# Performance work log

Measured on AMD Instinct MI355X. Metric: run time of the kernel, lower is better.

Reference implementation:

```python
"""Two layers of a bidirectional hybrid encoder trunk (Griffin-style gated parallel token mixers).

Each layer computes:
  h = RMSNorm(x)
  one combined input projection h @ w_in, whose columns are partitioned into
    A: windowed GQA (8 q heads, 2 kv heads, |i-j| <= 128, learned per-head sink logit, QK-norm + RoPE)
    B: bidirectional order-2 Hyena (v, x1, x2 after centred width-3 depthwise convs; implicit two-sided
       long filters from an FFN over sinusoidal position features times an exponential decay window,
       applied by FFT convolution with zero padding to 2L)
    C: differential attention (4 heads, two softmax maps per head, learned lambda, QK-norm + RoPE,
       per-head RMS sub-norm, dense over all keys in 128-query blocks)
    G: three per-channel sigmoid gate logits (one D_MODEL-wide gate per branch)
  each branch projected to D_MODEL, merged as sum_i sigmoid(G_i) * branch_i, then one output projection
  x = x + merged @ w_out
  x = x + SwiGLU(RMSNorm(x))
Inputs: x (BATCH, SEQ, D_MODEL) float32 plus per-layer parameters stacked along a leading DEPTH axis.
Output: (BATCH, SEQ, D_MODEL).
"""
import math
import jax
import jax.numpy as jnp
from jax import lax

D_MODEL = 1024
BATCH = 8
SEQ = 2048
DEPTH = 2

HEAD_DIM = 64
ROPE_THETA = 10000.0
RMS_EPS = 1e-6
NEG_INF = -1e30
BLOCK = 128

A_Q_HEADS = 8
A_KV_HEADS = 2
A_GROUP = A_Q_HEADS // A_KV_HEADS
WINDOW = 128
A_Q_WIDTH = A_Q_HEADS * HEAD_DIM
A_KV_WIDTH = A_KV_HEADS * HEAD_DIM

HY_WIDTH = D_MODEL // 2
HY_ORDER = 2
HY_DIRS = 2
HY_SHORT = 3
HY_BANDS = 16
HY_POS_DIM = 1 + 2 * HY_BANDS
HY_FILTER_HIDDEN = 64
HY_DECAY_TARGET = 1e-2
HY_FAST_PCT = 0.3
HY_SLOW_PCT = 1.5

C_HEADS = 4
C_WIDTH = C_HEADS * 2 * HEAD_DIM

N_BRANCH = 3
IN_SIZES = (A_Q_WIDTH, A_KV_WIDTH, A_KV_WIDTH, (HY_ORDER + 1) * HY_WIDTH, C_WIDTH, C_WIDTH, C_WIDTH, N_BRANCH * D_MODEL)
IN_COLS = sum(IN_SIZES)
IN_SPLITS = tuple(sum(IN_SIZES[:i + 1]) for i in range(len(IN_SIZES) - 1))

D_FF = -(-8 * D_MODEL // (3 * 256)) * 256


def rms_norm(x, g):
    xf = x.astype(jnp.float32)
    y = xf * lax.rsqrt(jnp.mean(xf * xf, axis=-1, keepdims=True) + RMS_EPS)
    return (y * g.astype(jnp.float32)).astype(x.dtype)


def rope_tables(seq):
    pos = jnp.arange(seq, dtype=jnp.float32)
    inv = ROPE_THETA ** (-jnp.arange(0, HEAD_DIM, 2, dtype=jnp.float32) / HEAD_DIM)
    ang = pos[:, None] * inv[None, :]
    return jnp.cos(ang), jnp.sin(ang)


def apply_rope(x, cos, sin):
    c = cos[None, :, None, :].astype(x.dtype)
    s = sin[None, :, None, :].astype(x.dtype)
    x1, x2 = jnp.split(x, 2, axis=-1)
    return jnp.concatenate([x1 * c - x2 * s, x2 * c + x1 * s], axis=-1)


def window_attention(q, k, v, sink):
    B, S = q.shape[0], q.shape[1]
    nb = S // BLOCK
    span = BLOCK + 2 * WINDOW
    qb = q.reshape(B, nb, BLOCK, A_KV_HEADS, A_GROUP, HEAD_DIM)
    pad = ((0, 0), (WINDOW, WINDOW), (0, 0), (0, 0))
    kp = jnp.pad(k, pad)
    vp = jnp.pad(v, pad)
    idx = jnp.arange(nb)[:, None] * BLOCK + jnp.arange(span)[None, :]
    kb = kp[:, idx]
    vb = vp[:, idx]
    s = jnp.einsum('bnqhgd,bnkhd->bnhgqk', qb, kb).astype(jnp.float32) / math.sqrt(HEAD_DIM)
    q_pos = jnp.arange(nb)[:, None] * BLOCK + jnp.arange(BLOCK)[None, :]
    k_pos = idx - WINDOW
    dist = k_pos[:, None, :] - q_pos[:, :, None]
    valid = (jnp.abs(dist) <= WINDOW) & (k_pos[:, None, :] >= 0) & (k_pos[:, None, :] < S)
    s = jnp.where(valid[None, :, None, None], s, NEG_INF)
    sink_b = jnp.broadcast_to(sink.astype(jnp.float32).reshape(A_KV_HEADS, A_GROUP)[None, None, :, :, None, None], s.shape[:-1] + (1,))
    p = jax.nn.softmax(jnp.concatenate([s, sink_b], axis=-1), axis=-1)[..., :-1]
    o = jnp.einsum('bnhgqk,bnkhd->bnqhgd', p.astype(v.dtype), vb)
    return o.reshape(B, S, A_Q_HEADS * HEAD_DIM)


def diff_attention(q, k, v, lam):
    B, S = q.shape[0], q.shape[1]
    nb = S // BLOCK
    qb = q.reshape(B, nb, BLOCK, C_HEADS, 2, HEAD_DIM).transpose(1, 0, 3, 4, 2, 5)
    kt = k.transpose(0, 2, 3, 1, 4)
    vt = v.transpose(0, 2, 1, 3)

    def one_block(qblk):
        s = jnp.einsum('bhcqd,bhckd->bhcqk', qblk, kt).astype(jnp.float32) / math.sqrt(HEAD_DIM)
        p = jax.nn.softmax(s, axis=-1)
        a = p[:, :, 0] - lam * p[:, :, 1]
        return jnp.einsum('bhqk,bhkd->bhqd', a.astype(v.dtype), vt)

    o = lax.map(one_block, qb)
    return o.transpose(1, 0, 3, 2, 4).reshape(B, S, C_HEADS, 2 * HEAD_DIM)


def short_conv(u, w, b):
    L = u.shape[1]
    up = jnp.pad(u, ((0, 0), (1, 1), (0, 0)))
    return up[:, :L] * w[0] + up[:, 1:L + 1] * w[1] + up[:, 2:] * w[2] + b


def hyena_filters(L, w1, b1, f1, w2, b2, f2, w3):
    f32 = jnp.float32
    pos = jnp.arange(L, dtype=f32)
    t = pos / max(L - 1, 1)
    bands = jnp.arange(1, HY_BANDS + 1, dtype=f32)
    ang = 2.0 * math.pi * pos[:, None] * bands[None, :] / L
    z = jnp.concatenate([t[:, None], jnp.cos(ang), jnp.sin(ang)], axis=-1)
    h = jnp.sin(f1.astype(f32) * (z @ w1.astype(f32) + b1.astype(f32)))
    h = jnp.sin(f2.astype(f32) * (h @ w2.astype(f32) + b2.astype(f32)))
    h = (h @ w3.astype(f32)).reshape(L, HY_ORDER, HY_DIRS, HY_WIDTH)
    min_decay = math.log(HY_DECAY_TARGET) / HY_SLOW_PCT
    max_decay = math.log(HY_DECAY_TARGET) / HY_FAST_PCT
    deltas = jnp.abs(jnp.linspace(min_decay, max_decay, HY_WIDTH, dtype=f32))
    decay = jnp.exp(-t[:, None] * deltas[None, :])
    h = h * decay[:, None, None, :]
    fwd, bwd = h[:, :, 0], h[:, :, 1]
    c = jnp.concatenate([fwd[:1] + bwd[:1], fwd[1:], jnp.zeros_like(fwd[:1]), bwd[1:][::-1]], axis=0)
    return c * lax.rsqrt(jnp.sum(c * c, axis=0, keepdims=True) + RMS_EPS)


def fft_conv(u, cf):
    L = u.shape[1]
    U = jnp.fft.rfft(u.astype(jnp.float32), n=2 * L, axis=1)
    y = jnp.fft.irfft(U * cf[None], n=2 * L, axis=1)[:, :L]
    return y.astype(u.dtype)


def hyena_branch(u, conv_w, conv_b, w1, b1, f1, w2, b2, f2, w3, hy_d):
    L = u.shape[1]
    u = short_conv(u, conv_w, conv_b)
    v, x1, x2 = jnp.split(u, 3, axis=-1)
    cf = jnp.fft.rfft(hyena_filters(L, w1, b1, f1, w2, b2, f2, w3), axis=0)
    z = x1 * (fft_conv(v, cf[:, 0]) + hy_d[0] * v)
    z = x2 * (fft_conv(z, cf[:, 1]) + hy_d[1] * z)
    return z


def setup_inputs(seed: int = 0) -> dict:
    key = jax.random.key(seed)
    ks = jax.random.split(key, 40)

    def nrm(i, shape, scale):
        return jax.random.normal(ks[i], shape, dtype=jnp.float32) * scale

    def gain(i, shape):
        return 1.0 + nrm(i, shape, 0.05)

    L = DEPTH
    return {
        'x': nrm(0, (BATCH, SEQ, D_MODEL), 1.0),
        'norm1_g': gain(1, (L, D_MODEL)),
        'w_in': nrm(2, (L, D_MODEL, IN_COLS), D_MODEL ** -0.5),
        'sink_a': nrm(3, (L, A_Q_HEADS), 0.5),
        'qn_a': gain(4, (L, HEAD_DIM)),
        'kn_a': gain(5, (L, HEAD_DIM)),
        'conv_w': nrm(6, (L, HY_SHORT, (HY_ORDER + 1) * HY_WIDTH), 0.6),
        'conv_b': nrm(7, (L, (HY_ORDER + 1) * HY_WIDTH), 0.01),
        'filt_w1': nrm(8, (L, HY_POS_DIM, HY_FILTER_HIDDEN), HY_POS_DIM ** -0.5),
        'filt_b1': nrm(9, (L, HY_FILTER_HIDDEN), 0.1),
        'filt_f1': gain(10, (L, HY_FILTER_HIDDEN)),
        'filt_w2': nrm(11, (L, HY_FILTER_HIDDEN, HY_FILTER_HIDDEN), HY_FILTER_HIDDEN ** -0.5),
        'filt_b2': nrm(12, (L, HY_FILTER_HIDDEN), 0.1),
        'filt_f2': gain(13, (L, HY_FILTER_HIDDEN)),
        'filt_w3': nrm(14, (L, HY_FILTER_HIDDEN, HY_ORDER * HY_DIRS * HY_WIDTH), HY_FILTER_HIDDEN ** -0.5),
        'hy_d': nrm(15, (L, HY_ORDER, HY_WIDTH), 0.1),
        'qn_c': gain(16, (L, HEAD_DIM)),
        'kn_c': gain(17, (L, HEAD_DIM)),
        'lam_q1': nrm(18, (L, HEAD_DIM), 0.1),
        'lam_k1': nrm(19, (L, HEAD_DIM), 0.1),
        'lam_q2': nrm(20, (L, HEAD_DIM), 0.1),
        'lam_k2': nrm(21, (L, HEAD_DIM), 0.1),
        'subln_c': gain(22, (L, 2 * HEAD_DIM)),
        'w_oa': nrm(23, (L, A_Q_WIDTH, D_MODEL), A_Q_WIDTH ** -0.5),
        'w_ob': nrm(24, (L, HY_WIDTH, D_MODEL), HY_WIDTH ** -0.5),
        'w_oc': nrm(25, (L, C_WIDTH, D_MODEL), C_WIDTH ** -0.5),
        'w_out': nrm(26, (L, D_MODEL, D_MODEL), D_MODEL ** -0.5),
        'norm2_g': gain(27, (L, D_MODEL)),
        'ffn_w1': nrm(28, (L, D_MODEL, D_FF), D_MODEL ** -0.5),
        'ffn_w3': nrm(29, (L, D_MODEL, D_FF), D_MODEL ** -0.5),
        'ffn_w2': nrm(30, (L, D_FF, D_MODEL), D_FF ** -0.5),
    }


def reference(x, norm1_g, w_in, sink_a, qn_a, kn_a, conv_w, conv_b, filt_w1, filt_b1, filt_f1, filt_w2, filt_b2, filt_f2, filt_w3, hy_d, qn_c, kn_c, lam_q1, lam_k1, lam_q2, lam_k2, subln_c, w_oa, w_ob, w_oc, w_out, norm2_g, ffn_w1, ffn_w3, ffn_w2):
    B, S = x.shape[0], x.shape[1]
    cos, sin = rope_tables(S)
    for l in range(DEPTH):
        h = rms_norm(x, norm1_g[l])
        proj = h @ w_in[l]
        qa, ka, va, hy_in, qc, kc, vc, gate_logits = jnp.split(proj, IN_SPLITS, axis=-1)

        qa = apply_rope(rms_norm(qa.reshape(B, S, A_Q_HEADS, HEAD_DIM), qn_a[l]), cos, sin)
        ka = apply_rope(rms_norm(ka.reshape(B, S, A_KV_HEADS, HEAD_DIM), kn_a[l]), cos, sin)
        va = va.reshape(B, S, A_KV_HEADS, HEAD_DIM)
        out_a = window_attention(qa, ka, va, sink_a[l])

        out_b = hyena_branch(hy_in, conv_w[l], conv_b[l], filt_w1[l], filt_b1[l], filt_f1[l], filt_w2[l], filt_b2[l], filt_f2[l], filt_w3[l], hy_d[l])

        lambda_init = 0.8 - 0.6 * math.exp(-0.3 * l)
        lam = (jnp.exp(jnp.sum(lam_q1[l].astype(jnp.float32) * lam_k1[l].astype(jnp.float32)))
               - jnp.exp(jnp.sum(lam_q2[l].astype(jnp.float32) * lam_k2[l].astype(jnp.float32)))
               + lambda_init)
        qc = apply_rope(rms_norm(qc.reshape(B, S, 2 * C_HEADS, HEAD_DIM), qn_c[l]), cos, sin).reshape(B, S, C_HEADS, 2, HEAD_DIM)
        kc = apply_rope(rms_norm(kc.reshape(B, S, 2 * C_HEADS, HEAD_DIM), kn_c[l]), cos, sin).reshape(B, S, C_HEADS, 2, HEAD_DIM)
        vc = vc.reshape(B, S, C_HEADS, 2 * HEAD_DIM)
        out_c = diff_attention(qc, kc, vc, lam)
        out_c = (rms_norm(out_c, subln_c[l]) * (1.0 - lambda_init)).reshape(B, S, C_WIDTH)

        g = jax.nn.sigmoid(gate_logits.astype(jnp.float32)).reshape(B, S, N_BRANCH, D_MODEL).astype(x.dtype)
        merged = (g[:, :, 0] * (out_a @ w_oa[l])
                  + g[:, :, 1] * (out_b @ w_ob[l])
                  + g[:, :, 2] * (out_c @ w_oc[l]))
        x = x + merged @ w_out[l]

        h2 = rms_norm(x, norm2_g[l])
        x = x + (jax.nn.silu(h2 @ ffn_w1[l]) * (h2 @ ffn_w3[l])) @ ffn_w2[l]
    return x
```

## Files before the change

### kernel.hip

```cpp
#include <hip/hip_runtime.h>
#include <hip/hip_cooperative_groups.h>
#include <cstdint>
#include <cstdio>
namespace cg = cooperative_groups;

#define LAS __attribute__((address_space(3)))
typedef unsigned short bf16_t;
typedef short bf16x8 __attribute__((ext_vector_type(8)));
typedef short s16x4 __attribute__((ext_vector_type(4)));
typedef float f32x2 __attribute__((ext_vector_type(2)));
typedef float f32x4 __attribute__((ext_vector_type(4)));
typedef float f32x16 __attribute__((ext_vector_type(16)));
typedef unsigned u32x2 __attribute__((ext_vector_type(2)));
typedef unsigned u32x4 __attribute__((ext_vector_type(4)));
typedef __bf16 bf16x2_t __attribute__((ext_vector_type(2)));

constexpr int DM = 1024, NBATCH = 8, SEQ = 2048, MTOK = NBATCH * SEQ, DEPTH = 2;
constexpr int INC = 6912, NMAIN = 3840, DFF = 2816;
constexpr float RMS_EPS = 1e-6f;
constexpr float LOG2E = 1.4426950408889634f;
constexpr float QSCALE = 0.125f * LOG2E;
constexpr int NTHREADS = 512;
constexpr int LDS_BYTES = 147456;

constexpr size_t MiB = 1u << 20;
constexpr size_t WS_CTL = 0;
constexpr size_t CTL_ROWSSA = 0;
constexpr size_t CTL_ROWSSB = 128 * 1024;
constexpr size_t CTL_COS = 256 * 1024;
constexpr size_t CTL_SIN = 512 * 1024;
constexpr size_t CTL_LAM = 768 * 1024;
constexpr size_t CTL_TW = 768 * 1024 + 256;
constexpr size_t CTL_H2 = 1 * MiB;
constexpr size_t CTL_BAR = 2 * MiB;
constexpr size_t CTL_BAR_BYTES = 32768;
constexpr int LDS_BARST = LDS_BYTES - 64;
constexpr size_t WS_W = 4 * MiB;
constexpr size_t W_IN = WS_W;
constexpr size_t W_OA = W_IN + (size_t)INC * DM * 2;
constexpr size_t W_OUT = W_OA + 3 * (size_t)DM * 512 * 2;
constexpr size_t W_13 = W_OUT + (size_t)DM * DM * 2;
constexpr size_t W_2 = W_13 + (size_t)2 * DFF * DM * 2;
constexpr size_t WS_XB = 39 * MiB;
constexpr size_t WS_QA = 71 * MiB;
constexpr size_t WS_OB = 87 * MiB;
constexpr size_t WS_QC = 103 * MiB;
constexpr size_t WS_G = 119 * MiB;
constexpr size_t G_KA = WS_G, G_VA = WS_G + 4 * MiB, G_HY = WS_G + 8 * MiB, G_KC = WS_G + 56 * MiB, G_VC = WS_G + 72 * MiB;
constexpr size_t WS_S = 207 * MiB;
constexpr size_t WS_XB8 = 239 * MiB;
constexpr size_t CTL_FCTA = 3 * MiB + 512 * 1024;
constexpr size_t WS_ROWSSA = 2 * MiB + 512 * 1024;
constexpr size_t WS_ROWSSB = 3 * MiB;
constexpr size_t WS_END = 255 * MiB;
constexpr int CTLW_W13MAX = 4096 + 256;
constexpr int CTLW_GWMAX = 4096;
static_assert(W_2 + (size_t)DM * DFF * 2 <= WS_XB, "weights fit");

struct Params {
    const float* in[31];
    float* out;
    unsigned char* ws;
    int lo, hi, coop, pad;
};
enum { I_X = 0, I_N1G, I_WIN, I_SINK, I_QNA, I_KNA, I_CONVW, I_CONVB, I_FW1, I_FB1, I_FF1, I_FW2, I_FB2, I_FF2, I_FW3, I_HYD, I_QNC, I_KNC, I_LQ1, I_LK1, I_LQ2, I_LK2, I_SUBLN,
       I_WOA, I_WOB, I_WOC, I_WOUT, I_N2G, I_FFW1, I_FFW3, I_FFW2 };

__device__ __forceinline__ unsigned pk2(float lo, float hi) { f32x2 v = {lo, hi}; bf16x2_t b = __builtin_convertvector(v, bf16x2_t); return __builtin_bit_cast(unsigned, b); }
__device__ __forceinline__ float bf2f(unsigned short b) { return __uint_as_float(((unsigned)b) << 16); }
__device__ __forceinline__ float bflo(unsigned w) { return __uint_as_float(w << 16); }
__device__ __forceinline__ float bfhi(unsigned w) { return __uint_as_float(w & 0xffff0000u); }
__device__ __forceinline__ unsigned short f2bf(float f) { return (unsigned short)(pk2(f, 0.f) & 0xffffu); }
__device__ __forceinline__ size_t opaque_zero() { unsigned z = 0; asm volatile("" : "+s"(z)); return (size_t)z; }
__device__ __forceinline__ float wave_sum(float v) {
#pragma unroll
    for (int o = 1; o < 64; o <<= 1) v += __shfl_xor(v, o);
    return v;
}
__device__ __forceinline__ void rows_rstd8(const float* rowss, int row0, float (&rs)[8]) {
    f32x4 q[8];
#pragma unroll
    for (int k = 0; k < 8; ++k) q[k] = *(const f32x4*)(rowss + (size_t)(row0 + (k >> 2) * 128 + (k & 3) * 16) * 4);
#pragma unroll
    for (int k = 0; k < 8; ++k) rs[k] = rsqrtf(((q[k][0] + q[k][1]) + (q[k][2] + q[k][3])) * (1.f / DM) + RMS_EPS);
}
__device__ __forceinline__ void rows_rstd8_lds(LAS const float* p, int fr, float (&rs)[8]) {
    f32x4 q[8];
#pragma unroll
    for (int k = 0; k < 8; ++k) q[k] = *(LAS const f32x4*)(p + (k >> 2) * 256 + ((k & 3) * 16 + fr) * 4);
#pragma unroll
    for (int k = 0; k < 8; ++k) rs[k] = rsqrtf(((q[k][0] + q[k][1]) + (q[k][2] + q[k][3])) * (1.f / DM) + RMS_EPS);
}
__device__ __forceinline__ int crow(int r, int hi) { return (r & 3) + 8 * (r >> 2) + 4 * hi; }

namespace pg8 {
constexpr int BM = 256, BK = 64, HALF = 128, HTB = HALF * BK * 2, STAGE_BYTES = 8 * HTB, NXCD = 8, WGM = 8;
constexpr int RS_OFF = STAGE_BYTES + 4096;
__host__ __device__ __forceinline__ int lds_byte(int r, int c) { const int st = (r >> 4) * 2 + (c >> 5), rr = r & 15, cc = c & 31, ob = rr * 64 + cc * 2; return st * 1024 + (ob ^ (((ob >> 9) & 1) << 5)); }
__host__ __device__ __forceinline__ void stage_rc(int b, int& R, int& C) { const int st = b / 1024, sb = b % 1024, swz = sb ^ (((sb >> 9) & 1) << 5); R = (st >> 1) * 16 + swz / 64; C = (st & 1) * 32 + (swz % 64) / 2; }
__host__ __device__ __forceinline__ int perm32(int rho) { const int n = rho >> 4, i = rho & 15; return 8 * (i >> 2) + 4 * n + (i & 3); }

struct Unit { int pm, pn, sub, half; };
struct Gemm { const bf16_t* A; const bf16_t* Bt; int M, N, K; size_t sA, sB; };

struct StaticOrder {
    int nM, nN, nwg, G, c;
    __host__ __device__ void init(int M, int N, int G_, int c_) { nM = M / BM; nN = N / BM; nwg = nM * nN; G = G_; c = c_; }
    __host__ __device__ void map(int L, Unit& u) const {
        int wgid = L; { const int q = nwg / NXCD, r = nwg % NXCD, xcd = wgid % NXCD, off = wgid / NXCD; wgid = (xcd < r ? xcd * (q + 1) : r * (q + 1) + (xcd - r) * q) + off; }
        const int nig = WGM * nN, gid = wgid / nig, fm = gid * WGM, gsz = (nM - fm) < WGM ? (nM - fm) : WGM;
        u.pm = fm + ((wgid % nig) % gsz); u.pn = (wgid % nig) / gsz; u.sub = 0; u.half = 0;
    }
    __host__ __device__ bool next(int i, Unit& u) const {
        const long L = (long)i * G + c; if (L >= nwg) return false;
        map((int)L, u); return true;
    }
};
struct TailSplitOrder {
    StaticOrder S; int full, rem;
    __device__ __forceinline__ void init(int M, int N, int G_, int c_) { S.init(M, N, G_, c_); full = (S.nwg / G_) * G_; rem = S.nwg - full; }
    __device__ __forceinline__ bool next(int i, Unit& u) const {
        const long L = (long)i * S.G + S.c;
        if (2 * rem != S.G || L < full) return S.next(i, u);
        if (i != full / S.G) return false;
        S.map(full + (S.c >> 1), u); u.half = 1 + (S.c & 1); return true;
    }
};
struct ChainOrder3 {
    StaticOrder S;
    __device__ __forceinline__ bool next(int i, Unit& u) const { const int q = i / 3; if (!S.next(q, u)) return false; u.sub = i - 3 * q; return true; }
};

typedef f32x4 Acc[2][2][4][2];
typedef int i32x4v __attribute__((ext_vector_type(4)));

template <class Epi, class Sched, bool ALIGN_EPI, bool SP2, bool ZERO, bool HALF_OK = false, bool I8 = false>
__device__ __forceinline__ void gemm_phase(LAS unsigned char* lds, const int tid, const Gemm g, const Sched& S, Epi& E, Acc& acc) {
    const int wid = __builtin_amdgcn_readfirstlane(tid >> 6), lane = tid & 63, wr = wid >> 2, wc = wid & 3, fr = lane & 15, fq = lane >> 4;
    constexpr int ES = I8 ? 1 : 2;
    const int K = g.K, nt = K * ES / (BK * 2);
    unsigned voffA[2], voffB[2];
#pragma unroll
    for (int i = 0; i < 2; ++i) { int R, C; stage_rc(tid * 16 + i * 8192, R, C); const int Rb = Epi::PERM ? ((R & ~31) + perm32(R & 31)) : R;
        voffA[i] = (unsigned)(R * K * ES + C * 2); voffB[i] = (unsigned)(Rb * K * ES + C * 2); }
    const size_t kstep = (size_t)(BK * 2);
    const size_t hstep = (size_t)HALF * K * ES;
    const size_t tstep = 2 * hstep;
    const unsigned ldsw = (unsigned)wid * 1024u;
    const int aoff = lds_byte(wr * 64 + fr, fq * 8), boff = lds_byte(wc * 32 + fr, fq * 8);
#define PG8_SA(b, h) (((b) * 2 + (h)) * HTB)
#define PG8_SB(b, h) ((4 + (b) * 2 + (h)) * HTB)
#define PG8_STAGE(bufoff, gbase, voff) do { _Pragma("unroll") for (int _i = 0; _i < 2; ++_i) \
        __builtin_amdgcn_global_load_lds((const unsigned*)((const char*)(gbase) + (voff)[_i]), (LAS unsigned*)(lds + (bufoff) + ldsw + _i * 8192), 16, 0, 0); } while (0)
#define PG8_LDA(dst, b, h) do { _Pragma("unroll") for (int m = 0; m < 4; ++m) _Pragma("unroll") for (int k = 0; k < 2; ++k) dst[m][k] = *(const LAS bf16x8*)(lds + PG8_SA(b, h) + aoff + m * 2048 + k * 1024); } while (0)
#define PG8_LDB(dst, b, h) do { _Pragma("unroll") for (int n = 0; n < 2; ++n) _Pragma("unroll") for (int k = 0; k < 2; ++k) dst[n][k] = *(const LAS bf16x8*)(lds + PG8_SB(b, h) + boff + n * 2048 + k * 1024); } while (0)
#define PG8_MMA(ai, bj, At, Bt) do { __builtin_amdgcn_s_setprio(1); _Pragma("unroll") for (int m = 0; m < 4; ++m) _Pragma("unroll") for (int n = 0; n < 2; ++n) { \
        _Pragma("unroll") for (int k = 0; k < 2; ++k) { \
        if constexpr (I8) acc[ai][bj][m][n] = __builtin_bit_cast(f32x4, __builtin_amdgcn_mfma_i32_16x16x64_i8(__builtin_bit_cast(i32x4v, Bt[n][k]), __builtin_bit_cast(i32x4v, At[m][k]), __builtin_bit_cast(i32x4v, acc[ai][bj][m][n]), 0, 0, 0)); \
        else acc[ai][bj][m][n] = __builtin_amdgcn_mfma_f32_16x16x32_bf16(Bt[n][k], At[m][k], acc[ai][bj][m][n], 0, 0, 0); } } \
        __builtin_amdgcn_s_setprio(0); } while (0)
#define PG8_WAIT_V(n) asm volatile("s_waitcnt vmcnt(" #n ")" ::: "memory")
#define PG8_WAIT_L(n) asm volatile("s_waitcnt lgkmcnt(" #n ")" ::: "memory")
#define PG8_BAR __builtin_amdgcn_s_barrier()
#define PG8_SCHED __builtin_amdgcn_sched_barrier(0)
#define PG8_ZERO_ACC() do { _Pragma("unroll") for (int a = 0; a < 2; ++a) _Pragma("unroll") for (int b = 0; b < 2; ++b) _Pragma("unroll") for (int m = 0; m < 4; ++m) _Pragma("unroll") for (int n = 0; n < 2; ++n) acc[a][b][m][n] = (f32x4){0.f, 0.f, 0.f, 0.f}; } while (0)
#define PG8_RS_LOAD(un, par) do { if constexpr (Epi::RS_LDS) { if (wc == 0) { _Pragma("unroll") for (int _a = 0; _a < 2; ++_a) \
        __builtin_amdgcn_global_load_lds((const unsigned*)(E.rowss + (size_t)((un).pm * 256 + _a * 128 + wr * 64 + lane) * 4), (LAS unsigned*)(lds + RS_OFF + (par) * 4096 + wr * 2048 + _a * 1024), 16, 0, 0); } } } while (0)
    Unit cur, nxt; int ui = 0;
    if (!S.next(0, cur)) return;
    if (ZERO) PG8_ZERO_ACC();
    PG8_RS_LOAD(cur, 0);
    bf16x8 At[4][2], B0[2][2], B1[2][2];
    const char* cA = (const char*)g.A + (size_t)cur.sub * g.sA + (size_t)cur.pm * tstep; const char* cB = (const char*)g.Bt + (size_t)cur.sub * g.sB + (size_t)cur.pn * tstep;
    if constexpr (SP2) {
        PG8_STAGE(PG8_SB(0, 0), cB, voffB); PG8_STAGE(PG8_SB(0, 1), cB + hstep, voffB); PG8_STAGE(PG8_SA(0, 0), cA, voffA); PG8_STAGE(PG8_SA(0, 1), cA + hstep, voffA);
        if (wr == 1) PG8_BAR;
        PG8_WAIT_V(2); PG8_BAR;
        PG8_STAGE(PG8_SB(1, 0), cB + kstep, voffB); PG8_STAGE(PG8_SA(1, 0), cA + kstep, voffA); PG8_STAGE(PG8_SB(1, 1), cB + hstep + kstep, voffB);
        PG8_WAIT_V(6); PG8_BAR;
    } else {
        PG8_STAGE(PG8_SB(0, 0), cB, voffB); PG8_STAGE(PG8_SA(0, 0), cA, voffA); PG8_STAGE(PG8_SB(0, 1), cB + hstep, voffB); PG8_STAGE(PG8_SA(0, 1), cA + hstep, voffA);
        if (wr == 1) PG8_BAR;
        PG8_WAIT_V(4); PG8_BAR;
        PG8_STAGE(PG8_SB(1, 0), cB + kstep, voffB); PG8_STAGE(PG8_SA(1, 0), cA + kstep, voffA); PG8_STAGE(PG8_SB(1, 1), cB + hstep + kstep, voffB);
        PG8_WAIT_V(6); PG8_BAR;
    }
    for (;;) {
        const bool has_next = S.next(ui + 1, nxt);
        const char* nA = has_next ? (const char*)g.A + (size_t)nxt.sub * g.sA + (size_t)nxt.pm * tstep : cA; const char* nB = has_next ? (const char*)g.Bt + (size_t)nxt.sub * g.sB + (size_t)nxt.pn * tstep : cB;
        const bool do0 = !HALF_OK || cur.half != 2, do1 = !HALF_OK || cur.half != 1;
#pragma unroll 1
        for (int t = 0; t < nt; t += 2) {
            const bool last = (t == nt - 2);
            const char* a1 = cA + (size_t)(t + 1) * kstep;
            const char* a2 = last ? nA : cA + (size_t)(t + 2) * kstep; const char* b2 = last ? nB : cB + (size_t)(t + 2) * kstep;
            const char* a3 = a2 + kstep; const char* b3 = b2 + kstep;
            if constexpr (SP2) {
            PG8_LDB(B0, 0, 0); PG8_LDB(B1, 0, 1); PG8_SCHED; if (do0) PG8_LDA(At, 0, 0); PG8_STAGE(PG8_SA(1, 1), a1 + hstep, voffA);
            PG8_WAIT_V(8); PG8_WAIT_L(0); PG8_BAR; if (do0) { PG8_MMA(0, 0, At, B0); PG8_MMA(0, 1, At, B1); } PG8_BAR; PG8_SCHED;
            if (do1) PG8_LDA(At, 0, 1); PG8_STAGE(PG8_SB(0, 0), b2, voffB); PG8_STAGE(PG8_SB(0, 1), b2 + hstep, voffB); PG8_STAGE(PG8_SA(0, 0), a2, voffA);
            PG8_WAIT_V(8); PG8_WAIT_L(0); PG8_BAR; if (do1) { PG8_MMA(1, 0, At, B0); PG8_MMA(1, 1, At, B1); } PG8_BAR; PG8_SCHED;
            PG8_LDB(B0, 1, 0); PG8_LDB(B1, 1, 1); PG8_SCHED; if (do0) PG8_LDA(At, 1, 0); PG8_STAGE(PG8_SA(0, 1), a2 + hstep, voffA);
            PG8_WAIT_V(8); PG8_WAIT_L(0); PG8_BAR; if (do0) { PG8_MMA(0, 0, At, B0); PG8_MMA(0, 1, At, B1); } PG8_BAR; PG8_SCHED;
            if (do1) PG8_LDA(At, 1, 1); PG8_STAGE(PG8_SB(1, 0), b3, voffB); PG8_STAGE(PG8_SB(1, 1), b3 + hstep, voffB); PG8_STAGE(PG8_SA(1, 0), a3, voffA);
            PG8_WAIT_V(8); PG8_WAIT_L(0); PG8_BAR; if (do1) { PG8_MMA(1, 0, At, B0); PG8_MMA(1, 1, At, B1); } PG8_BAR; PG8_SCHED;
            } else {
            PG8_LDB(B0, 0, 0); PG8_SCHED; PG8_LDA(At, 0, 0); PG8_STAGE(PG8_SA(1, 1), a1 + hstep, voffA);
            PG8_WAIT_L(8); PG8_BAR; PG8_WAIT_L(0); PG8_MMA(0, 0, At, B0); PG8_BAR; PG8_SCHED;
            PG8_LDB(B1, 0, 1); PG8_STAGE(PG8_SB(0, 0), b2, voffB);
            PG8_BAR; PG8_WAIT_L(0); PG8_MMA(0, 1, At, B1); PG8_BAR;
            PG8_LDA(At, 0, 1); PG8_STAGE(PG8_SA(0, 0), a2, voffA);
            PG8_BAR; PG8_WAIT_L(0); PG8_MMA(1, 0, At, B0); PG8_BAR; PG8_SCHED;
            PG8_STAGE(PG8_SB(0, 1), b2 + hstep, voffB);
            PG8_WAIT_V(6); PG8_BAR; PG8_MMA(1, 1, At, B1); PG8_BAR;
            PG8_LDB(B0, 1, 0); PG8_SCHED; PG8_LDA(At, 1, 0); PG8_STAGE(PG8_SA(0, 1), a2 + hstep, voffA);
            PG8_WAIT_L(8); PG8_BAR; PG8_WAIT_L(0); PG8_MMA(0, 0, At, B0); PG8_BAR; PG8_SCHED;
            PG8_LDB(B1, 1, 1); PG8_STAGE(PG8_SB(1, 0), b3, voffB);
            PG8_BAR; PG8_WAIT_L(0); PG8_MMA(0, 1, At, B1); PG8_BAR;
            PG8_LDA(At, 1, 1); PG8_STAGE(PG8_SA(1, 0), a3, voffA);
            PG8_BAR; PG8_WAIT_L(0); PG8_MMA(1, 0, At, B0); PG8_BAR; PG8_SCHED;
            PG8_STAGE(PG8_SB(1, 1), b3 + hstep, voffB);
            PG8_WAIT_V(6); PG8_BAR; PG8_MMA(1, 1, At, B1); PG8_BAR;
            }
        }
        if constexpr (ALIGN_EPI) { if (wr == 0) PG8_BAR; }
        if constexpr (Epi::RS_LDS) E.rsl = (LAS const float*)(lds + RS_OFF + (ui & 1) * 4096 + wr * 2048);
        const bool keep = E(acc, cur, wr, wc, fr, fq);
        if (!has_next) break;
        if (!keep) PG8_ZERO_ACC();
        cur = nxt; cA = nA; cB = nB; ++ui;
        PG8_RS_LOAD(cur, ui & 1);
        if constexpr (ALIGN_EPI) { if (wr == 1) PG8_BAR; }
    }
    PG8_WAIT_V(0);
    if constexpr (!ALIGN_EPI) { if (wr == 0) PG8_BAR; }
    PG8_BAR;
#undef PG8_SA
#undef PG8_SB
#undef PG8_STAGE
#undef PG8_LDA
#undef PG8_LDB
#undef PG8_MMA
#undef PG8_WAIT_V
#undef PG8_WAIT_L
#undef PG8_BAR
#undef PG8_SCHED
#undef PG8_ZERO_ACC
#undef PG8_RS_LOAD
}
}

struct EpiInProj {
    static constexpr bool PERM = true, RS_LDS = true;
    LAS const float* rsl;
    const float* rowss; const unsigned* csT; const unsigned* gp;
    bf16_t *QA, *KA, *VA, *QC, *KC, *VC, *HY;
    __device__ __forceinline__ bool operator()(pg8::Acc& acc, const pg8::Unit& u, int wr, int wc, int fr, int fq) const {
        const int g = 4 * u.pn + wc;
        int kind, ld, hd, gty = 0; bf16_t* dst;
        if (g < 8)       { kind = 2; dst = QA; ld = 512; hd = g; gty = 0; }
        else if (g < 10) { kind = 1; dst = KA; ld = 128; hd = g - 8; gty = 1; }
        else if (g < 12) { kind = 0; dst = VA; ld = 128; hd = g - 10; }
        else if (g < 20) { kind = 2; dst = QC; ld = 512; hd = g - 12; gty = 2; }
        else if (g < 28) { kind = 1; dst = KC; ld = 512; hd = g - 20; gty = 3; }
        else if (g < 36) { kind = 0; dst = VC; ld = 512; hd = g - 28; }
        else             { kind = 0; dst = HY; ld = 1536; hd = g - 36; }
        const int col0 = 64 * hd + 8 * fq;
        const float qs = (kind == 2) ? QSCALE : 1.f;
        float rs8[8]; rows_rstd8_lds(rsl, fr, rs8);
        const int rowb = u.pm * 256 + wr * 64 + fr;
        if (kind == 0) {
#pragma unroll
            for (int ai = 0; ai < 2; ++ai)
#pragma unroll
                for (int m = 0; m < 4; ++m) {
                    const int row = rowb + ai * 128 + m * 16;
                    const float rstd = rs8[ai * 4 + m];
                    const f32x4 a0 = acc[ai][0][m][0] * rstd, a1 = acc[ai][0][m][1] * rstd, b0 = acc[ai][1][m][0] * rstd, b1 = acc[ai][1][m][1] * rstd;
                    u32x4 wa, wb;
                    wa.x = pk2(a0[0], a0[1]); wa.y = pk2(a0[2], a0[3]); wa.z = pk2(a1[0], a1[1]); wa.w = pk2(a1[2], a1[3]);
                    wb.x = pk2(b0[0], b0[1]); wb.y = pk2(b0[2], b0[3]); wb.z = pk2(b1[0], b1[1]); wb.w = pk2(b1[2], b1[3]);
                    if (g >= 36) {
                        bf16_t* rp = dst + ((size_t)(8 * hd + fq) * MTOK + row) * 8;
                        *(u32x4*)rp = wa; *(u32x4*)(rp + (size_t)4 * MTOK * 8) = wb;
                    } else {
                        bf16_t* rp = dst + (size_t)row * ld + col0;
                        *(u32x4*)rp = wa; *(u32x4*)(rp + 32) = wb;
                    }
                }
        } else {
            const u32x4 gq0 = *(const u32x4*)(gp + gty * 32 + 8 * fq), gq1 = *(const u32x4*)(gp + gty * 32 + 8 * fq + 4);
            u32x4 cs[2][2];
            { const unsigned* cp = csT + (rowb & (SEQ - 1)) * 32 + 8 * fq; cs[0][0] = *(const u32x4*)cp; cs[0][1] = *(const u32x4*)(cp + 4); }
#pragma unroll
            for (int it = 0; it < 8; ++it) {
                const int ai = it >> 2, m = it & 3;
                const int row = rowb + ai * 128 + m * 16;
                if (it + 1 < 8) { const int nrow = rowb + ((it + 1) >> 2) * 128 + ((it + 1) & 3) * 16; const unsigned* cp = csT + (nrow & (SEQ - 1)) * 32 + 8 * fq;
                    cs[(it + 1) & 1][0] = *(const u32x4*)cp; cs[(it + 1) & 1][1] = *(const u32x4*)(cp + 4); }
                const float rstd = rs8[it];
                float ss = 0.f;
#pragma unroll
                for (int n = 0; n < 2; ++n)
#pragma unroll
                    for (int i = 0; i < 4; ++i) { const float x = acc[ai][0][m][n][i], y = acc[ai][1][m][n][i]; ss += x * x + y * y; }
                ss += __shfl_xor(ss, 16); ss += __shfl_xor(ss, 32);
                const float f = rstd * rsqrtf(ss * rstd * rstd * (1.f / 64.f) + RMS_EPS) * qs;
                u32x4 wa, wb;
#pragma unroll
                for (int n = 0; n < 2; ++n) {
                    const u32x4 gq = n ? gq1 : gq0, cq = cs[it & 1][n];
                    float ra[4], rb[4];
#pragma unroll
                    for (int i = 0; i < 4; ++i) {
                        const float ga = (float)__builtin_bit_cast(_Float16, (unsigned short)(gq[i] & 0xffffu)), gb = (float)__builtin_bit_cast(_Float16, (unsigned short)(gq[i] >> 16));
                        const float c = (float)__builtin_bit_cast(_Float16, (unsigned short)(cq[i] & 0xffffu)), sn = (float)__builtin_bit_cast(_Float16, (unsigned short)(cq[i] >> 16));
                        const float x = acc[ai][0][m][n][i] * (f * ga), y = acc[ai][1][m][n][i] * (f * gb);
                        ra[i] = x * c - y * sn; rb[i] = y * c + x * sn;
                    }
                    if (n == 0) { wa.x = pk2(ra[0], ra[1]); wa.y = pk2(ra[2], ra[3]); wb.x = pk2(rb[0], rb[1]); wb.y = pk2(rb[2], rb[3]); }
                    else        { wa.z = pk2(ra[0], ra[1]); wa.w = pk2(ra[2], ra[3]); wb.z = pk2(rb[0], rb[1]); wb.w = pk2(rb[2], rb[3]); }
                }
                bf16_t* rp = dst + (size_t)row * ld + col0;
                *(u32x4*)rp = wa; *(u32x4*)(rp + 32) = wb;
                asm volatile("" ::: "memory");
            }
        }
        return false;
    }
};

#ifndef MERGE_PD
#define MERGE_PD 2
#endif
__device__ __forceinline__ unsigned gate_q(float a) {
    const float t = __builtin_amdgcn_fmed3f(__builtin_fmaf(__builtin_amdgcn_exp2f(a), 1.f / 255.f, 1.f / 255.f), 0.f, 1.f);
    return __builtin_bit_cast(unsigned, __builtin_amdgcn_rcpf(t) + 8388608.f);
}
__device__ __forceinline__ unsigned pack_b0(unsigned u0, unsigned u1, unsigned u2, unsigned u3) {
    return __builtin_amdgcn_perm(__builtin_amdgcn_perm(u3, u2, 0x0c0c0400u), __builtin_amdgcn_perm(u1, u0, 0x0c0c0400u), 0x05040100u);
}
struct EpiGate {
    static constexpr bool PERM = true, RS_LDS = true;
    LAS const float* rsl;
    int tid; const float* rowss; float wk; u32x4* scr0;
    __device__ __forceinline__ bool operator()(pg8::Acc& acc, const pg8::Unit& u, int wr, int wc, int fr, int fq) const {
        u32x4* scr = scr0 + ((size_t)(u.pm * 4 + u.pn) * 3 + u.sub) * 8 * 512 + tid;
        float rs8[8];
#pragma unroll
        for (int k = 0; k < 8; ++k) rs8[k] = rsl[(k >> 2) * 256 + ((k & 3) * 16 + fr) * 4];
#pragma unroll
        for (int ai = 0; ai < 2; ++ai)
#pragma unroll
            for (int m = 0; m < 4; ++m) {
                const float rs = rs8[ai * 4 + m] * (-LOG2E * wk);
                unsigned pw[4];
#pragma unroll
                for (int bj = 0; bj < 2; ++bj) {
                    const pg8::i32x4v i0 = __builtin_bit_cast(pg8::i32x4v, acc[ai][bj][m][0]), i1 = __builtin_bit_cast(pg8::i32x4v, acc[ai][bj][m][1]);
                    const f32x4 v0 = {(float)i0[0], (float)i0[1], (float)i0[2], (float)i0[3]}, v1 = {(float)i1[0], (float)i1[1], (float)i1[2], (float)i1[3]};
                    pw[bj * 2] = pack_b0(gate_q(v0[0] * rs), gate_q(v0[1] * rs), gate_q(v0[2] * rs), gate_q(v0[3] * rs));
                    pw[bj * 2 + 1] = pack_b0(gate_q(v1[0] * rs), gate_q(v1[1] * rs), gate_q(v1[2] * rs), gate_q(v1[3] * rs));
                }
                u32x4 w; w.x = pw[0]; w.y = pw[1]; w.z = pw[2]; w.w = pw[3];
                scr[(size_t)(ai * 4 + m) * 512] = w;
            }
        return false;
    }
};
__device__ __forceinline__ float ub(unsigned w, int k) { return (float)((w >> (8 * k)) & 0xffu); }
struct EpiMerge {
    static constexpr bool PERM = true, RS_LDS = false;
    static constexpr int PD = MERGE_PD;
    int tid; const u32x4* scr0; bf16_t* merged;
    __device__ __forceinline__ bool operator()(pg8::Acc& acc, const pg8::Unit& u, int wr, int wc, int fr, int fq) const {
        const int sub = u.sub;
        const u32x4* sa_p = scr0 + ((size_t)(u.pm * 4 + u.pn) * 3 + sub) * 8 * 512 + tid;
        u32x4 wa[8], wb[8];
#pragma unroll
        for (int it = 0; it < PD; ++it) { wa[it] = sa_p[(size_t)it * 512]; if (sub < 2) wb[it] = sa_p[(size_t)(8 + it) * 512]; }
#pragma unroll
        for (int it = 0; it < 8; ++it) {
            const int ai = it >> 2, m = it & 3;
            const int row = u.pm * 256 + ai * 128 + wr * 64 + m * 16 + fr;
            if (it + PD < 8) { wa[it + PD] = sa_p[(size_t)(it + PD) * 512]; if (sub < 2) wb[it + PD] = sa_p[(size_t)(8 + it + PD) * 512]; }
#pragma unroll
            for (int bj = 0; bj < 2; ++bj) {
                f32x4& v0 = acc[ai][bj][m][0]; f32x4& v1 = acc[ai][bj][m][1];
                const unsigned a0 = bj ? wa[it].z : wa[it].x, a1 = bj ? wa[it].w : wa[it].y;
                if (sub < 2) {
                    const unsigned b0 = bj ? wb[it].z : wb[it].x, b1 = bj ? wb[it].w : wb[it].y;
#pragma unroll
                    for (int i = 0; i < 4; ++i) { v0[i] *= ub(a0, i) * __builtin_amdgcn_rcpf(ub(b0, i)); v1[i] *= ub(a1, i) * __builtin_amdgcn_rcpf(ub(b1, i)); }
                } else {
                    constexpr float C = 1.f / 255.f;
                    u32x4 w; w.x = pk2(v0[0] * (ub(a0, 0) * C), v0[1] * (ub(a0, 1) * C)); w.y = pk2(v0[2] * (ub(a0, 2) * C), v0[3] * (ub(a0, 3) * C));
                    w.z = pk2(v1[0] * (ub(a1, 0) * C), v1[1] * (ub(a1, 1) * C)); w.w = pk2(v1[2] * (ub(a1, 2) * C), v1[3] * (ub(a1, 3) * C));
                    *(u32x4*)(merged + (size_t)row * DM + u.pn * 256 + bj * 128 + wc * 32 + 8 * fq) = w;
                }
            }
            asm volatile("" ::: "memory");
        }
        return sub < 2;
    }
};

template <bool FINAL> struct EpiResid {
    static constexpr bool PERM = true, RS_LDS = false;
    bf16_t* xb; float* xout; float* rowss; bool dry; LAS float* red; int tid;
    __device__ __forceinline__ bool operator()(pg8::Acc& acc, const pg8::Unit& u, int wr, int wc, int fr, int fq) const {
        if (dry) return false;
#pragma unroll
        for (int ai = 0; ai < 2; ++ai)
#pragma unroll
            for (int m = 0; m < 4; ++m) {
                const int row = u.pm * 256 + ai * 128 + wr * 64 + m * 16 + fr;
                float ss = 0.f;
#pragma unroll
                for (int bj = 0; bj < 2; ++bj) {
                    const size_t off = (size_t)row * DM + u.pn * 256 + bj * 128 + wc * 32 + 8 * fq;
                    const u32x4 xo = *(const u32x4*)(xb + off);
                    const f32x4 a0 = acc[ai][bj][m][0], a1 = acc[ai][bj][m][1];
                    float xn[8] = {bflo(xo.x) + a0[0], bfhi(xo.x) + a0[1], bflo(xo.y) + a0[2], bfhi(xo.y) + a0[3], bflo(xo.z) + a1[0], bfhi(xo.z) + a1[1], bflo(xo.w) + a1[2], bfhi(xo.w) + a1[3]};
                    if (FINAL) {
                        *(f32x4*)(xout + off) = (f32x4){xn[0], xn[1], xn[2], xn[3]}; *(f32x4*)(xout + off + 4) = (f32x4){xn[4], xn[5], xn[6], xn[7]};
                    } else {
                        u32x4 w; w.x = pk2(xn[0], xn[1]); w.y = pk2(xn[2], xn[3]); w.z = pk2(xn[4], xn[5]); w.w = pk2(xn[6], xn[7]);
                        *(u32x4*)(xb + off) = w;
                        const float r[8] = {bflo(w.x), bfhi(w.x), bflo(w.y), bfhi(w.y), bflo(w.z), bfhi(w.z), bflo(w.w), bfhi(w.w)};
#pragma unroll
                        for (int i = 0; i < 8; ++i) ss += r[i] * r[i];
                    }
                }
                if (!FINAL) { ss += __shfl_xor(ss, 16); ss += __shfl_xor(ss, 32); if (fq == 0) red[(ai * 128 + wr * 64 + m * 16 + fr) * 4 + wc] = ss; }
            }
        if (!FINAL) {
            asm volatile("s_waitcnt lgkmcnt(0)" ::: "memory"); __builtin_amdgcn_s_barrier(); asm volatile("" ::: "memory");
            if (tid < 256) { const f32x4 p = *(const LAS f32x4*)(red + tid * 4); rowss[(size_t)(u.pm * 256 + tid) * 4 + u.pn] = (p[0] + p[1]) + (p[2] + p[3]); }
            asm volatile("s_waitcnt lgkmcnt(0)" ::: "memory"); __builtin_amdgcn_s_barrier(); asm volatile("" ::: "memory");
        }
        return false;
    }
};

struct EpiSwiGLU {
    static constexpr bool PERM = true, RS_LDS = true;
    LAS const float* rsl;
    const float* rowss; float wk; bf16_t* act; bool dry;
    __device__ __forceinline__ bool operator()(pg8::Acc& acc, const pg8::Unit& u, int wr, int wc, int fr, int fq) const {
        if (dry) return false;
        float rs8[8];
#pragma unroll
        for (int k = 0; k < 8; ++k) rs8[k] = rsl[(k >> 2) * 256 + ((k & 3) * 16 + fr) * 4] * wk;
#pragma unroll
        for (int ai = 0; ai < 2; ++ai) {
            if (u.half == 2 - ai) continue;
#pragma unroll
            for (int m = 0; m < 4; ++m) {
                const int row = u.pm * 256 + ai * 128 + wr * 64 + m * 16 + fr;
                const float rstd = rs8[ai * 4 + m];
                float o[8];
#pragma unroll
                for (int n = 0; n < 2; ++n) {
                    const pg8::i32x4v ia = __builtin_bit_cast(pg8::i32x4v, acc[ai][0][m][n]), ib = __builtin_bit_cast(pg8::i32x4v, acc[ai][1][m][n]);
#pragma unroll
                    for (int i = 0; i < 4; ++i) {
                        const float a = (float)ia[i] * rstd, b = (float)ib[i] * rstd;
                        o[4 * n + i] = a * __builtin_amdgcn_rcpf(1.f + __builtin_amdgcn_exp2f(-a * LOG2E)) * b;
                    }
                }
                u32x4 w; w.x = pk2(o[0], o[1]); w.y = pk2(o[2], o[3]); w.z = pk2(o[4], o[5]); w.w = pk2(o[6], o[7]);
                *(u32x4*)(act + (size_t)row * DFF + u.pn * 128 + wc * 32 + 8 * fq) = w;
            }
        }
        return false;
    }
};

#define XB_TMO      128
#define XB_XCNT(j)  (256  + 64 * (j))
#define XB_XSUB(j)  (1280 + 64 * (j))
#define XB_XGEN(j)  (2304 + 64 * (j))
#define XB_TOP      3328
#define XB_TOPGEN   3392
#define XCD_BAR_WORDS 3456
#define XB_SPIN_CAP (1u << 18)
__device__ __forceinline__ unsigned xb_ld(unsigned* p)              { return __hip_atomic_load(p, __ATOMIC_RELAXED, __HIP_MEMORY_SCOPE_AGENT); }
__device__ __forceinline__ unsigned xb_add(unsigned* p, unsigned v) { return __hip_atomic_fetch_add(p, v, __ATOMIC_RELAXED, __HIP_MEMORY_SCOPE_AGENT); }
__device__ __forceinline__ unsigned xb_xcc_id() { return (unsigned)__builtin_amdgcn_s_getreg((3 << 11) | 20) & 0xFu; }
#define XB_SPIN(cond, bar) do { unsigned _sp = 0; while (cond) { __builtin_amdgcn_s_sleep(1); \
    if ((++_sp & 255u) == 0u) { if (xb_ld(&(bar)[XB_TMO])) break; if (_sp > XB_SPIN_CAP) { atomicAdd(&(bar)[XB_TMO], 1u); break; } } } } while (0)
struct XcdBarrier { unsigned* bar; unsigned x; volatile LAS unsigned* st; };
__device__ __forceinline__ XcdBarrier xcd_barrier_post(unsigned* bar, volatile LAS unsigned* st) {
    XcdBarrier b; b.bar = bar; b.x = xb_xcc_id(); b.st = st;
    if (threadIdx.x == 0) (void)xb_add(&bar[XB_XCNT(b.x)], 1u);
    return b;
}
__device__ __forceinline__ void xcd_barrier_complete(unsigned* bar, unsigned x, unsigned& nloc, unsigned& nx) {
    const unsigned G = gridDim.x * gridDim.y * gridDim.z;
    unsigned sum, cnt, mine, sp = 0u;
    for (;;) {
        sum = 0u; cnt = 0u; mine = 0u;
#pragma unroll
        for (unsigned j = 0; j < 16; ++j) { const unsigned c = xb_ld(&bar[XB_XCNT(j)]); sum += c; cnt += (c > 0u) ? 1u : 0u; mine = (j == x) ? c : mine; }
        if (sum == G) break;
        __builtin_amdgcn_s_sleep(1);
        if ((++sp & 255u) == 0u) { if (xb_ld(&bar[XB_TMO])) break; if (sp > XB_SPIN_CAP) { atomicAdd(&bar[XB_TMO], 1u); break; } }
    }
    nloc = mine > 0u ? mine : 1u; nx = cnt > 0u ? cnt : 1u;
}
__device__ __forceinline__ void xcd_barrier(const XcdBarrier& b) {
    asm volatile("s_waitcnt vmcnt(0)" ::: "memory");
    __syncthreads();
    if (threadIdx.x == 0) {
        unsigned* bar = b.bar;
        __builtin_amdgcn_s_waitcnt(0);
        unsigned nloc = b.st[0], nx = b.st[1];
        if (nloc == 0u) { xcd_barrier_complete(bar, b.x, nloc, nx); b.st[0] = nloc; b.st[1] = nx; }
        const unsigned old = xb_add(&bar[XB_XSUB(b.x)], 1u);
        const unsigned gen = old / nloc;
        if (old + 1u == (gen + 1u) * nloc) {
            __builtin_amdgcn_fence(__ATOMIC_RELEASE, "agent");
            asm volatile("s_waitcnt vmcnt(0)" ::: "memory");
            const unsigned og = xb_add(&bar[XB_TOP], 1u);
            const unsigned tg = og / nx;
            if (og + 1u == (tg + 1u) * nx) xb_add(&bar[XB_TOPGEN], 1u);
            else XB_SPIN(xb_ld(&bar[XB_TOPGEN]) == tg, bar);
            __builtin_amdgcn_fence(__ATOMIC_ACQUIRE, "agent");
            xb_add(&bar[XB_XGEN(b.x)], 1u);
            asm volatile("s_waitcnt vmcnt(0)" ::: "memory");
        } else {
            XB_SPIN(xb_ld(&bar[XB_XGEN(b.x)]) == gen, bar);
            __builtin_amdgcn_fence(__ATOMIC_ACQUIRE, "agent");
            asm volatile("s_waitcnt vmcnt(0)" ::: "memory");
        }
    }
    __syncthreads();
}

struct Frame {
    LAS unsigned char* lds;
    int tid, lane, wave, G, bid;
    bool dry;
    const Params* P;
};

template <bool WANTMAX = false>
__device__ __forceinline__ float transpose_item(const float* W, int N, int k0, int n0, bf16_t* WT, int K, int drow_lo, int drow_hi, const float* gain, LAS float* scr, int lane) {
    float mx = 0.f;
#pragma unroll
    for (int h = 0; h < 2; ++h) {
        f32x4 v[8];
#pragma unroll
        for (int i = 0; i < 8; ++i) { const int kk = 4 * (8 * h + i) + (lane >> 4); v[i] = __builtin_nontemporal_load((const f32x4*)(W + (size_t)(k0 + kk) * N + n0 + 4 * (lane & 15))); }
#pragma unroll
        for (int i = 0; i < 8; ++i) { const int kk = 4 * (8 * h + i) + (lane >> 4); f32x4 w = v[i]; if (gain) w = w * gain[k0 + kk];
            if (WANTMAX) mx = fmaxf(mx, fmaxf(fmaxf(fabsf(w[0]), fabsf(w[1])), fmaxf(fabsf(w[2]), fabsf(w[3]))));
            LAS float* d = scr + kk * 65 + 4 * (lane & 15); d[0] = w[0]; d[1] = w[1]; d[2] = w[2]; d[3] = w[3]; }
    }
    asm volatile("s_waitcnt lgkmcnt(0)" ::: "memory");
    const int c = lane & 7;
#pragma unroll
    for (int j = 0; j < 8; ++j) { const int n = (lane >> 3) + 8 * j; const LAS float* s = scr + (8 * c) * 65 + n;
        u32x4 o; o.x = pk2(s[0 * 65], s[1 * 65]); o.y = pk2(s[2 * 65], s[3 * 65]); o.z = pk2(s[4 * 65], s[5 * 65]); o.w = pk2(s[6 * 65], s[7 * 65]);
        const int drow = (n < 32) ? drow_lo + n : drow_hi + n - 32;
        *(u32x4*)(WT + (size_t)drow * K + k0 + 8 * c) = o; }
    asm volatile("s_waitcnt lgkmcnt(0)" ::: "memory");
    return mx;
}
__device__ __forceinline__ unsigned q8(float t) { return __builtin_bit_cast(unsigned, __builtin_amdgcn_fmed3f(t, -127.f, 127.f) + 12582912.f); }
__device__ __forceinline__ float absmax_item(const float* W, int N, int k0, int n0, const float* gain, int lane) {
    float mx = 0.f;
#pragma unroll
    for (int h = 0; h < 2; ++h) {
        f32x4 v[8];
#pragma unroll
        for (int i = 0; i < 8; ++i) { const int kk = 4 * (8 * h + i) + (lane >> 4); v[i] = *(const f32x4*)(W + (size_t)(k0 + kk) * N + n0 + 4 * (lane & 15)); }
#pragma unroll
        for (int i = 0; i < 8; ++i) { const int kk = 4 * (8 * h + i) + (lane >> 4); const float g = fabsf(gain[k0 + kk]);
            mx = fmaxf(mx, g * fmaxf(fmaxf(fabsf(v[i][0]), fabsf(v[i][1])), fmaxf(fabsf(v[i][2]), fabsf(v[i][3])))); }
    }
#pragma unroll
    for (int o = 32; o > 0; o >>= 1) mx = fmaxf(mx, __shfl_xor(mx, o));
    return mx;
}
__device__ __forceinline__ void transpose_item_i8(const float* W, int N, int k0, int n0, unsigned char* WT8, int K, int drow0, const float* gain, float scale, LAS float* scr, int lane) {
#pragma unroll
    for (int h = 0; h < 2; ++h) {
        f32x4 v[8];
#pragma unroll
        for (int i = 0; i < 8; ++i) { const int kk = 4 * (8 * h + i) + (lane >> 4); v[i] = __builtin_nontemporal_load((const f32x4*)(W + (size_t)(k0 + kk) * N + n0 + 4 * (lane & 15))); }
#pragma unroll
        for (int i = 0; i < 8; ++i) { const int kk = 4 * (8 * h + i) + (lane >> 4); const f32x4 w = v[i] * (gain[k0 + kk] * scale);
            LAS float* d = scr + kk * 65 + 4 * (lane & 15); d[0] = w[0]; d[1] = w[1]; d[2] = w[2]; d[3] = w[3]; }
    }
    asm volatile("s_waitcnt lgkmcnt(0)" ::: "memory");
    const int c = lane & 7;
#pragma unroll
    for (int j = 0; j < 8; ++j) { const int n = (lane >> 3) + 8 * j; const LAS float* s = scr + (8 * c) * 65 + n;
        const unsigned lo = pack_b0(q8(s[0 * 65]), q8(s[1 * 65]), q8(s[2 * 65]), q8(s[3 * 65])), hi = pack_b0(q8(s[4 * 65]), q8(s[5 * 65]), q8(s[6 * 65]), q8(s[7 * 65]));
        *(u32x2*)(WT8 + (size_t)(drow0 + n) * K + k0 + 8 * c) = (u32x2){lo, hi}; }
    asm volatile("s_waitcnt lgkmcnt(0)" ::: "memory");
}
__device__ __forceinline__ int inproj_base(int g) {
    if (g < 8) return 64 * g;
    if (g < 10) return 512 + 64 * (g - 8);
    if (g < 12) return 640 + 64 * (g - 10);
    if (g < 20) return 2304 + 64 * (g - 12);
    if (g < 28) return 2816 + 64 * (g - 20);
    if (g < 36) return 3328 + 64 * (g - 28);
    return 768 + 64 * (g - 36);
}
__device__ __forceinline__ void p0_weights(const Frame& F, int l) {
    const Params& P = *F.P;
    LAS float* scr = (LAS float*)(F.lds + F.wave * 16640);
    const int gw = F.bid * 8 + F.wave, NGW = F.G * 8;
    unsigned char* ws = P.ws + opaque_zero();
    const float* w_in = P.in[I_WIN] + (size_t)l * DM * INC;
    const float* n1g = P.in[I_N1G] + l * DM; const float* n2g = P.in[I_N2G] + l * DM;
    constexpr int N1 = 60 * 16, N2 = 48 * 16, N3 = 3 * 128, N4 = 256, N5 = 2 * 44 * 16, N6 = 44 * 16;
    constexpr int NIT = N1 + N2 + N3 + N4 + N5 + N6;
    for (int it = gw; it < NIT; it += NGW) {
        int r = it;
        if (r < N1) { const int g = r / 16, kb = r % 16; const int d0 = 256 * (g >> 2) + 32 * (g & 3);
            transpose_item(w_in, INC, 64 * kb, inproj_base(g), (bf16_t*)(ws + W_IN), DM, d0, d0 + 128, n1g, scr, F.lane); continue; }
        r -= N1;
        if (r < N2) { const int cb = r / 16, kb = r % 16;
            const float mx = absmax_item(w_in, INC, 64 * kb, NMAIN + 64 * cb, n1g, F.lane);
            if (F.lane == 0) atomicMax((unsigned*)(ws + CTL_BAR) + CTLW_GWMAX + 16 * l, __builtin_bit_cast(unsigned, mx)); continue; }
        r -= N2;
        if (r < N3) { const int w = r / 128, q = r % 128, cb = q / 8, kb = q % 8;
            const float* src = P.in[I_WOA + w] + (size_t)l * 512 * DM;
            transpose_item(src, DM, 64 * kb, 64 * cb, (bf16_t*)(ws + W_OA) + (size_t)w * DM * 512, 512, 64 * cb, 64 * cb + 32, nullptr, scr, F.lane); continue; }
        r -= N3;
        if (r < N4) { const int cb = r / 16, kb = r % 16;
            transpose_item(P.in[I_WOUT] + (size_t)l * DM * DM, DM, 64 * kb, 64 * cb, (bf16_t*)(ws + W_OUT), DM, 64 * cb, 64 * cb + 32, nullptr, scr, F.lane); continue; }
        r -= N4;
        if (r < N5) { const int which = r / (44 * 16), q = r % (44 * 16), cb = q / 16, kb = q % 16; const int c = 64 * cb;
            const float* src = P.in[which ? I_FFW3 : I_FFW1] + (size_t)l * DM * DFF; const int d0 = 256 * (c >> 7) + 128 * which + (c & 127);
            float mx = transpose_item<true>(src, DFF, 64 * kb, c, (bf16_t*)(ws + W_13), DM, d0, d0 + 32, n2g, scr, F.lane);
#pragma unroll
            for (int o = 32; o > 0; o >>= 1) mx = fmaxf(mx, __shfl_xor(mx, o));
            if (F.lane == 0) atomicMax((unsigned*)(ws + CTL_BAR) + CTLW_W13MAX + 16 * l, __builtin_bit_cast(unsigned, mx)); continue; }
        r -= N5;
        { const int cb = r / 44, kb = r % 44;
            transpose_item(P.in[I_FFW2] + (size_t)l * DFF * DM, DM, 64 * kb, 64 * cb, (bf16_t*)(ws + W_2), DFF, 64 * cb, 64 * cb + 32, nullptr, scr, F.lane); }
    }
}
__device__ __forceinline__ void p0_misc(const Frame& F) {
    const Params& P = *F.P;
    unsigned char* ws = P.ws + opaque_zero();
    const int gw = F.bid * 8 + F.wave, NGW = F.G * 8, lane = F.lane;
    const int gt = F.bid * NTHREADS + F.tid, NGT = F.G * NTHREADS;
    float* rowssA = (float*)(ws + WS_ROWSSA);
    const float* x = P.in[I_X]; bf16_t* xb = (bf16_t*)(ws + WS_XB);
    for (int m = gw; m < MTOK; m += NGW) {
        const f32x4* xr = (const f32x4*)(x + (size_t)m * DM) + lane;
        float s = 0.f; f32x4 v[4];
#pragma unroll
        for (int j = 0; j < 4; ++j) { v[j] = __builtin_nontemporal_load(xr + 64 * j); s += v[j][0] * v[j][0] + v[j][1] * v[j][1] + v[j][2] * v[j][2] + v[j][3] * v[j][3]; }
        s = wave_sum(s);
        u32x2* o = (u32x2*)(xb + (size_t)m * DM) + lane;
#pragma unroll
        for (int j = 0; j < 4; ++j) { u32x2 w; w.x = pk2(v[j][0], v[j][1]); w.y = pk2(v[j][2], v[j][3]); o[64 * j] = w; }
        if (lane < 4) rowssA[(size_t)m * 4 + lane] = (lane == 0) ? s : 0.f;
    }
    unsigned* csT = (unsigned*)(ws + CTL_COS);
    for (int i = gt; i < SEQ * 32; i += NGT) { const int pos = i >> 5, k = i & 31;
        const double inv = exp(-(double)k / 32.0 * log(10000.0)); const double ang = (double)pos * inv;
        const _Float16 ch = (_Float16)(float)cos(ang), sh = (_Float16)(float)sin(ang);
        csT[i] = (unsigned)__builtin_bit_cast(unsigned short, ch) | ((unsigned)__builtin_bit_cast(unsigned short, sh) << 16); }
    f32x2* tw = (f32x2*)(ws + CTL_TW);
    for (int i = gt; i < 2048; i += NGT) { float s, c; sincospif(-(float)i * (1.f / 2048.f), &s, &c); tw[i] = (f32x2){c, s}; }
    { unsigned* gp = (unsigned*)(ws + CTL_SIN);
      for (int i = gt; i < DEPTH * 4 * 32; i += NGT) { const int l = i >> 7, ty = (i >> 5) & 3, d = i & 31;
          const float* gsrc = P.in[ty == 0 ? I_QNA : (ty == 1 ? I_KNA : (ty == 2 ? I_QNC : I_KNC))] + l * 64;
          const _Float16 lo = (_Float16)gsrc[d], hi = (_Float16)gsrc[d + 32];
          gp[i] = (unsigned)__builtin_bit_cast(unsigned short, lo) | ((unsigned)__builtin_bit_cast(unsigned short, hi) << 16); } }
    if (gt < DEPTH) { const int l = gt; float a = 0.f, b = 0.f;
        for (int i = 0; i < 64; ++i) { a += P.in[I_LQ1][l * 64 + i] * P.in[I_LK1][l * 64 + i]; b += P.in[I_LQ2][l * 64 + i] * P.in[I_LK2][l * 64 + i]; }
        const float li = 0.8f - 0.6f * expf(-0.3f * (float)l);
        ((float*)(ws + CTL_LAM))[l] = expf(a) - expf(b) + li; }
    float* H2 = (float*)(ws + CTL_H2);
    for (int it = gw; it < DEPTH * SEQ; it += NGW) {
        const int l = it / SEQ, t = it % SEQ;
        const float* w1 = P.in[I_FW1] + l * 33 * 64; const float* w2 = P.in[I_FW2] + l * 64 * 64;
        const int band = (lane & 15) + 1; const int ph = (t * band) & 2047;
        float sv, cv; sincospif((float)ph * (1.f / 1024.f), &sv, &cv);
        float pre = P.in[I_FB1][l * 64 + lane] + ((float)t / (float)(SEQ - 1)) * w1[lane];
#pragma unroll
        for (int k = 0; k < 16; ++k) { pre += __shfl(cv, k) * w1[(1 + k) * 64 + lane]; pre += __shfl(sv, k) * w1[(17 + k) * 64 + lane]; }
        const float h1 = sinf(P.in[I_FF1][l * 64 + lane] * pre);
        float pre2 = P.in[I_FB2][l * 64 + lane];
        for (int j = 0; j < 64; ++j) pre2 += __shfl(h1, j) * w2[j * 64 + lane];
        ((bf16_t*)H2)[(size_t)it * 64 + lane] = f2bf(sinf(P.in[I_FF2][l * 64 + lane] * pre2));
    }
}

__device__ __forceinline__ f32x2 cmul(f32x2 a, f32x2 b) { return (f32x2){a.x * b.x - a.y * b.y, a.x * b.y + a.y * b.x}; }
__device__ __forceinline__ f32x2 cmulc(f32x2 a, f32x2 b) { return (f32x2){a.x * b.x + a.y * b.y, a.y * b.x - a.x * b.y}; }
__device__ __forceinline__ f32x2 mul_mi(f32x2 a) { return (f32x2){a.y, -a.x}; }
__device__ __forceinline__ f32x2 mul_pi(f32x2 a) { return (f32x2){-a.y, a.x}; }
constexpr float RS2 = 0.70710678118654752f;
__device__ __forceinline__ int pidx(int i) { return i + (i >> 3); }
struct Tw3 { f32x2 w1, w2, w3; };
struct TwF { f32x2 w1, s1, w2, s2, w3, s3; };
struct TwI { f32x2 c1, t1, c2, t2, c3, t3; };
__device__ __forceinline__ f32x2 cm2(f32x2 a, f32x2 w, f32x2 s) { const f32x2 t = (f32x2){a.x, a.x} * w; return __builtin_elementwise_fma((f32x2){a.y, a.y}, s, t); }
__device__ __forceinline__ TwF tw_fwd(const Tw3& t) { return TwF{t.w1, (f32x2){-t.w1.y, t.w1.x}, t.w2, (f32x2){-t.w2.y, t.w2.x}, t.w3, (f32x2){-t.w3.y, t.w3.x}}; }
__device__ __forceinline__ TwI tw_inv(const Tw3& t) { return TwI{(f32x2){t.w1.x, -t.w1.y}, (f32x2){t.w1.y, t.w1.x}, (f32x2){t.w2.x, -t.w2.y}, (f32x2){t.w2.y, t.w2.x}, (f32x2){t.w3.x, -t.w3.y}, (f32x2){t.w3.y, t.w3.x}}; }
template <bool UNIT> __device__ __forceinline__ void r8_fwd(f32x2 (&v)[8], const TwF& T) {
    {
        f32x2 d0 = v[0] - v[4], d1 = v[1] - v[5], d2 = v[2] - v[6], d3 = v[3] - v[7];
        v[0] = v[0] + v[4]; v[1] = v[1] + v[5]; v[2] = v[2] + v[6]; v[3] = v[3] + v[7];
        d1 = (f32x2){(d1.x + d1.y) * RS2, (d1.y - d1.x) * RS2};
        d2 = mul_mi(d2);
        d3 = (f32x2){(d3.y - d3.x) * RS2, -(d3.x + d3.y) * RS2};
        if (UNIT) { v[4] = d0; v[5] = d1; v[6] = d2; v[7] = d3; }
        else { v[4] = cm2(d0, T.w1, T.s1); v[5] = cm2(d1, T.w1, T.s1); v[6] = cm2(d2, T.w1, T.s1); v[7] = cm2(d3, T.w1, T.s1); }
    }
#pragma unroll
    for (int q = 0; q < 8; q += 4) {
        const f32x2 d0 = v[q] - v[q + 2], d1 = mul_mi(v[q + 1] - v[q + 3]);
        v[q] = v[q] + v[q + 2]; v[q + 1] = v[q + 1] + v[q + 3];
        if (UNIT) { v[q + 2] = d0; v[q + 3] = d1; } else { v[q + 2] = cm2(d0, T.w2, T.s2); v[q + 3] = cm2(d1, T.w2, T.s2); }
    }
#pragma unroll
    for (int q = 0; q < 8; q += 2) { const f32x2 d = v[q] - v[q + 1]; v[q] = v[q] + v[q + 1]; v[q + 1] = UNIT ? d : cm2(d, T.w3, T.s3); }
}
template <bool UNIT> __device__ __forceinline__ void r8_inv(f32x2 (&v)[8], const TwI& T) {
#pragma unroll
    for (int q = 0; q < 8; q += 2) { const f32x2 b = UNIT ? v[q + 1] : cm2(v[q + 1], T.c3, T.t3), a = v[q]; v[q] = a + b; v[q + 1] = a - b; }
#pragma unroll
    for (int q = 0; q < 8; q += 4) {
        const f32x2 b0 = UNIT ? v[q + 2] : cm2(v[q + 2], T.c2, T.t2), b1 = mul_pi(UNIT ? v[q + 3] : cm2(v[q + 3], T.c2, T.t2)), a0 = v[q], a1 = v[q + 1];
        v[q] = a0 + b0; v[q + 2] = a0 - b0; v[q + 1] = a1 + b1; v[q + 3] = a1 - b1;
    }
    {
        const f32x2 b0 = UNIT ? v[4] : cm2(v[4], T.c1, T.t1); f32x2 b1 = UNIT ? v[5] : cm2(v[5], T.c1, T.t1); const f32x2 b2 = mul_pi(UNIT ? v[6] : cm2(v[6], T.c1, T.t1)); f32x2 b3 = UNIT ? v[7] : cm2(v[7], T.c1, T.t1);
        b1 = (f32x2){(b1.x - b1.y) * RS2, (b1.x + b1.y) * RS2};
        b3 = (f32x2){-(b3.x + b3.y) * RS2, (b3.x - b3.y) * RS2};
        const f32x2 a0 = v[0], a1 = v[1], a2 = v[2], a3 = v[3];
        v[0] = a0 + b0; v[4] = a0 - b0; v[1] = a1 + b1; v[5] = a1 - b1; v[2] = a2 + b2; v[6] = a2 - b2; v[3] = a3 + b3; v[7] = a3 - b3;
    }
}
__device__ __forceinline__ void wave_lds_sync() { asm volatile("s_waitcnt lgkmcnt(0)" ::: "memory"); }
struct FftTw { Tw3 w512, w64, w8; };
__device__ __forceinline__ Tw3 tw3_make(int e) {
    Tw3 t; float s, c;
    sincospif(-(float)e * (1.f / 2048.f), &s, &c); t.w1 = (f32x2){c, s};
    sincospif(-(float)(2 * e) * (1.f / 2048.f), &s, &c); t.w2 = (f32x2){c, s};
    sincospif(-(float)(4 * e) * (1.f / 2048.f), &s, &c); t.w3 = (f32x2){c, s};
    return t;
}
__device__ __forceinline__ FftTw fft_twiddles(int tid) { FftTw t; t.w512 = tw3_make(tid); t.w64 = tw3_make(8 * (tid & 63)); t.w8 = tw3_make(64 * (tid & 7)); return t; }
template <int SP> __device__ __forceinline__ int fft_base(int tid) { return (tid / SP) * 8 * SP + (tid & (SP - 1)); }
template <int SP> __device__ __forceinline__ void fft_ld(const LAS f32x2* X, int tid, f32x2 (&v)[8]) {
    const int base = fft_base<SP>(tid);
#pragma unroll
    for (int j = 0; j < 8; ++j) v[j] = X[pidx(base + j * SP)];
}
template <int SP> __device__ __forceinline__ void fft_st(LAS f32x2* X, int tid, const f32x2 (&v)[8]) {
    const int base = fft_base<SP>(tid);
#pragma unroll
    for (int j = 0; j < 8; ++j) X[pidx(base + j * SP)] = v[j];
}
template <int SP> __device__ __forceinline__ void fft_pass_fwd(LAS f32x2* X, int tid, const Tw3& w) { const TwF T = tw_fwd(w); f32x2 v[8]; fft_ld<SP>(X, tid, v); r8_fwd<false>(v, T); fft_st<SP>(X, tid, v); }
template <int SP> __device__ __forceinline__ void fft_pass_inv(LAS f32x2* X, int tid, const Tw3& w) { const TwI T = tw_inv(w); f32x2 v[8]; fft_ld<SP>(X, tid, v); r8_inv<false>(v, T); fft_st<SP>(X, tid, v); }

constexpr int HY_STG = 0, HY_STG_BYTES = 2 * 2050 * 16, HY_X = 65664, HY_X_BYTES = 4608 * 8, HY_RED = HY_X + HY_X_BYTES;
static_assert(HY_STG_BYTES <= HY_X && HY_X + 2 * HY_X_BYTES <= LDS_BARST, "hyena lds");

constexpr int HM_RS = 192, HM_PLANE = 32 * HM_RS, HM_STG = 0, HM_STG_BYTES = 16 * HM_PLANE;
constexpr int HM_FT = HM_STG_BYTES, HM_FRS = 136, HM_FTBL = 64 * HM_FRS;
constexpr int HM_WT = HM_FT + 3 * HM_FTBL, HM_END = HM_WT + 4096 * 4;
static_assert(HM_END + 128 <= LDS_BARST, "hyena mfma lds");
__device__ __forceinline__ bf16x8 hm_ld_tr(const LAS unsigned char* p) {
    const s16x4 lo4 = __builtin_amdgcn_ds_read_tr16_b64_v4i16((LAS s16x4*)p);
    const s16x4 hi4 = __builtin_amdgcn_ds_read_tr16_b64_v4i16((LAS s16x4*)(p + 4 * HM_RS));
    return (bf16x8){lo4[0], lo4[1], lo4[2], lo4[3], hi4[0], hi4[1], hi4[2], hi4[3]};
}
__device__ __forceinline__ bf16x8 hm_ld2(const LAS unsigned char* p, int off2) {
    const u32x2 a = *(const LAS u32x2*)p, b = *(const LAS u32x2*)(p + off2);
    return __builtin_bit_cast(bf16x8, (u32x4){a.x, a.y, b.x, b.y});
}
__device__ __forceinline__ bf16x8 hm_pack(const f32x16& t, int s) {
    u32x4 w; w.x = pk2(t[8 * s + 0], t[8 * s + 1]); w.y = pk2(t[8 * s + 2], t[8 * s + 3]); w.z = pk2(t[8 * s + 4], t[8 * s + 5]); w.w = pk2(t[8 * s + 6], t[8 * s + 7]);
    return __builtin_bit_cast(bf16x8, w);
}
#define HM_MFMA(a, b, c) __builtin_amdgcn_mfma_f32_32x32x16_bf16(a, b, c, 0, 0, 0)
struct HmF3 { bf16x8 r, i, n; };
__device__ __forceinline__ HmF3 hm_ldf(const LAS unsigned char* fp, int off2) { HmF3 f; f.r = hm_ld2(fp, off2); f.i = hm_ld2(fp + HM_FTBL, off2); f.n = hm_ld2(fp + 2 * HM_FTBL, off2); return f; }
__device__ __forceinline__ void hm_conv_wave(LAS unsigned char* lds, int lane, int ch, const f32x2* H) {
    const int r32 = lane & 31, h = lane >> 5;
    LAS unsigned char* PR = lds + HM_STG + (ch * 2) * HM_PLANE; LAS unsigned char* PI = PR + HM_PLANE;
    const LAS unsigned char* FT = lds + HM_FT; const LAS unsigned* WT = (const LAS unsigned*)(lds + HM_WT);
    f32x16 xr[2], xi[2];
#pragma unroll
    for (int nt = 0; nt < 2; ++nt)
#pragma unroll
        for (int r = 0; r < 16; ++r) { xr[nt][r] = 0.f; xi[nt][r] = 0.f; }
    const int trow0 = 8 * h + ((lane & 15) >> 2), tcol0 = 16 * ((lane >> 4) & 1) + 4 * (lane & 3);
#pragma unroll 1
    for (int c1 = 0; c1 < 2; ++c1) {
        const int k1 = 32 * c1 + r32;
        bf16x8 yrB[4], yiB[4];
        {
            const LAS unsigned char* fb = FT + k1 * HM_FRS + 8 * h * 2;
            bf16x8 aR = hm_ld_tr(PR + trow0 * HM_RS + tcol0 * 2), aI = hm_ld_tr(PI + trow0 * HM_RS + tcol0 * 2);
            HmF3 f = hm_ldf(fb, 8);
#pragma unroll
            for (int rt = 0; rt < 2; ++rt) {
                f32x16 yr, yi;
#pragma unroll
                for (int r = 0; r < 16; ++r) { yr[r] = 0.f; yi[r] = 0.f; }
#pragma unroll
                for (int ks = 0; ks < 2; ++ks) {
                    const int g = 2 * rt + ks;
                    bf16x8 aRn = aR, aIn = aI; HmF3 fn = f;
                    if (g + 1 < 4) { const int rt2 = (g + 1) >> 1, ks2 = (g + 1) & 1;
                        aRn = hm_ld_tr(PR + (16 * ks2 + trow0) * HM_RS + (32 * rt2 + tcol0) * 2); aIn = hm_ld_tr(PI + (16 * ks2 + trow0) * HM_RS + (32 * rt2 + tcol0) * 2);
                        fn = hm_ldf(fb + 16 * ks2 * 2, 8); }
                    yr = HM_MFMA(aR, f.r, yr); yr = HM_MFMA(aI, f.n, yr);
                    yi = HM_MFMA(aR, f.i, yi); yi = HM_MFMA(aI, f.r, yi);
                    asm volatile("" ::: "memory");
                    aR = aRn; aI = aIn; f = fn;
                }
#pragma unroll
                for (int r = 0; r < 16; ++r) {
                    const int n2 = 32 * rt + (r & 3) + 8 * (r >> 2) + 4 * h;
                    const unsigned w = WT[k1 * n2];
                    const float wr = (float)__builtin_bit_cast(_Float16, (unsigned short)(w & 0xffffu)), wi = (float)__builtin_bit_cast(_Float16, (unsigned short)(w >> 16));
                    const float a = yr[r], b = yi[r];
                    yr[r] = a * wr - b * wi; yi[r] = a * wi + b * wr;
                }
#pragma unroll
                for (int s = 0; s < 2; ++s) { yrB[2 * rt + s] = hm_pack(yr, s); yiB[2 * rt + s] = hm_pack(yi, s); }
            }
        }
        bf16x8 zrA[4], ziA[4];
#pragma unroll
        for (int kt = 0; kt < 2; ++kt) {
            f32x16 zr, zi;
#pragma unroll
            for (int r = 0; r < 16; ++r) { zr[r] = 0.f; zi[r] = 0.f; }
            f32x2 hv[16];
#pragma unroll
            for (int r = 0; r < 16; ++r) hv[r] = H[(32 * kt + (r & 3) + 8 * (r >> 2) + 4 * h) * 64 + k1];
            const LAS unsigned char* fb = FT + (32 * kt + r32) * HM_FRS + 4 * h * 2;
            HmF3 f = hm_ldf(fb, 16);
#pragma unroll
            for (int q = 0; q < 4; ++q) {
                HmF3 fn = f; if (q + 1 < 4) fn = hm_ldf(fb + 16 * (q + 1) * 2, 16);
                zr = HM_MFMA(f.r, yrB[q], zr); zr = HM_MFMA(f.n, yiB[q], zr);
                zi = HM_MFMA(f.i, yrB[q], zi); zi = HM_MFMA(f.r, yiB[q], zi);
                asm volatile("" ::: "memory");
                f = fn;
            }
#pragma unroll
            for (int r = 0; r < 16; ++r) {
                const float a = zr[r], b = zi[r];
                zr[r] = a * hv[r].x - b * hv[r].y; zi[r] = a * hv[r].y + b * hv[r].x;
            }
#pragma unroll
            for (int s = 0; s < 2; ++s) { zrA[2 * kt + s] = hm_pack(zr, s); ziA[2 * kt + s] = hm_pack(zi, s); }
        }
#pragma unroll
        for (int nt = 0; nt < 2; ++nt) {
            const int n2 = 32 * nt + r32;
            f32x16 vr, vi;
#pragma unroll
            for (int r = 0; r < 16; ++r) { vr[r] = 0.f; vi[r] = 0.f; }
            const LAS unsigned char* fb = FT + n2 * HM_FRS + 4 * h * 2;
            HmF3 f = hm_ldf(fb, 16);
#pragma unroll
            for (int q = 0; q < 4; ++q) {
                HmF3 fn = f; if (q + 1 < 4) fn = hm_ldf(fb + 16 * (q + 1) * 2, 16);
                vr = HM_MFMA(zrA[q], f.r, vr); vr = HM_MFMA(ziA[q], f.i, vr);
                vi = HM_MFMA(ziA[q], f.r, vi); vi = HM_MFMA(zrA[q], f.n, vi);
                asm volatile("" ::: "memory");
                f = fn;
            }
            const LAS unsigned char* f4 = FT + r32 * HM_FRS + (32 * c1 + 4 * h) * 2;
            HmF3 g0 = hm_ldf(f4, 16), g1 = hm_ldf(f4 + 16 * 2, 16);
#pragma unroll
            for (int r = 0; r < 16; ++r) {
                const int kk = 32 * c1 + (r & 3) + 8 * (r >> 2) + 4 * h;
                const unsigned w = WT[kk * n2];
                const float wr = (float)__builtin_bit_cast(_Float16, (unsigned short)(w & 0xffffu)), wi = (float)__builtin_bit_cast(_Float16, (unsigned short)(w >> 16));
                const float a = vr[r], b = vi[r];
                vr[r] = a * wr + b * wi; vi[r] = b * wr - a * wi;
            }
            {
                const bf16x8 vrB = hm_pack(vr, 0), viB = hm_pack(vi, 0);
                xr[nt] = HM_MFMA(g0.r, vrB, xr[nt]); xr[nt] = HM_MFMA(g0.i, viB, xr[nt]);
                xi[nt] = HM_MFMA(g0.r, viB, xi[nt]); xi[nt] = HM_MFMA(g0.n, vrB, xi[nt]);
            }
            {
                const bf16x8 vrB = hm_pack(vr, 1), viB = hm_pack(vi, 1);
                xr[nt] = HM_MFMA(g1.r, vrB, xr[nt]); xr[nt] = HM_MFMA(g1.i, viB, xr[nt]);
                xi[nt] = HM_MFMA(g1.r, viB, xi[nt]); xi[nt] = HM_MFMA(g1.n, vrB, xi[nt]);
            }
            asm volatile("" ::: "memory");
        }
    }
    asm volatile("s_waitcnt lgkmcnt(0)" ::: "memory");
#pragma unroll
    for (int nt = 0; nt < 2; ++nt)
#pragma unroll
        for (int r = 0; r < 16; ++r) {
            const int n1 = (r & 3) + 8 * (r >> 2) + 4 * h, off = n1 * HM_RS + (32 * nt + r32) * 2;
            *(LAS unsigned short*)(PR + off) = f2bf(xr[nt][r]); *(LAS unsigned short*)(PI + off) = f2bf(xi[nt][r]);
        }
}
__device__ __forceinline__ void hm_init_tables(LAS unsigned char* lds, int tid) {
    for (int i = tid; i < 4096; i += NTHREADS) {
        const int a = i >> 6, b = i & 63; float s, c; sincospif(-(float)((a * b) & 63) * (1.f / 32.f), &s, &c);
        LAS unsigned short* fp = (LAS unsigned short*)(lds + HM_FT + a * HM_FRS + b * 2);
        fp[0] = f2bf(c); fp[HM_FTBL / 2] = f2bf(s); fp[HM_FTBL] = f2bf(-s);
        float s2, c2; sincospif(-(float)i * (1.f / 2048.f), &s2, &c2);
        const _Float16 ch_ = (_Float16)c2, sh_ = (_Float16)s2;
        ((LAS unsigned*)(lds + HM_WT))[i] = (unsigned)__builtin_bit_cast(unsigned short, ch_) | ((unsigned)__builtin_bit_cast(unsigned short, sh_) << 16);
    }
}
__device__ __forceinline__ void hm_spec_wave(const LAS unsigned char* lds, int lane, int cc, int c1, float scale, float dd, f32x2* dst) {
    const int r32 = lane & 31, h = lane >> 5, k1 = 32 * c1 + r32;
    const LAS unsigned char* PR = lds + HM_STG + cc * (64 * HM_RS);
    const LAS unsigned char* FT = lds + HM_FT; const LAS unsigned* WT = (const LAS unsigned*)(lds + HM_WT);
    const int trow0 = 8 * h + ((lane & 15) >> 2), tcol0 = 16 * ((lane >> 4) & 1) + 4 * (lane & 3);
    bf16x8 yrB[4], yiB[4];
#pragma unroll
    for (int rt = 0; rt < 2; ++rt) {
        f32x16 yr, yi;
#pragma unroll
        for (int r = 0; r < 16; ++r) { yr[r] = 0.f; yi[r] = 0.f; }
#pragma unroll
        for (int ks = 0; ks < 4; ++ks) {
            const bf16x8 aR = hm_ld_tr(PR + (16 * ks + trow0) * HM_RS + (32 * rt + tcol0) * 2);
            const LAS unsigned char* fp = FT + k1 * HM_FRS + (16 * ks + 8 * h) * 2;
            const bf16x8 bFr = hm_ld2(fp, 8), bFi = hm_ld2(fp + HM_FTBL, 8);
            yr = HM_MFMA(aR, bFr, yr); yi = HM_MFMA(aR, bFi, yi);
            asm volatile("" ::: "memory");
        }
#pragma unroll
        for (int r = 0; r < 16; ++r) {
            const int n2 = 32 * rt + (r & 3) + 8 * (r >> 2) + 4 * h;
            const unsigned w = WT[k1 * n2];
            const float wr = (float)__builtin_bit_cast(_Float16, (unsigned short)(w & 0xffffu)), wi = (float)__builtin_bit_cast(_Float16, (unsigned short)(w >> 16));
            const float a = yr[r], b = yi[r];
            yr[r] = a * wr - b * wi; yi[r] = a * wi + b * wr;
        }
#pragma unroll
        for (int s = 0; s < 2; ++s) { yrB[2 * rt + s] = hm_pack(yr, s); yiB[2 * rt + s] = hm_pack(yi, s); }
    }
#pragma unroll
    for (int kt = 0; kt < 2; ++kt) {
        f32x16 zr, zi;
#pragma unroll
        for (int r = 0; r < 16; ++r) { zr[r] = 0.f; zi[r] = 0.f; }
#pragma unroll
        for (int q = 0; q < 4; ++q) {
            const HmF3 f = hm_ldf(FT + (32 * kt + r32) * HM_FRS + (16 * q + 4 * h) * 2, 16);
            zr = HM_MFMA(f.r, yrB[q], zr); zr = HM_MFMA(f.n, yiB[q], zr);
            zi = HM_MFMA(f.i, yrB[q], zi); zi = HM_MFMA(f.r, yiB[q], zi);
            asm volatile("" ::: "memory");
        }
#pragma unroll
        for (int r = 0; r < 16; ++r) {
            const int k2 = 32 * kt + (r & 3) + 8 * (r >> 2) + 4 * h;
            dst[k2 * 64 + k1] = (f32x2){zr[r] * scale + dd, zi[r] * scale};
        }
    }
}
constexpr int HM_W3L = HM_END + 128;
static_assert(HM_W3L + 32 * HM_FRS <= LDS_BARST, "spectra lds");
__device__ __forceinline__ void spectra_phase(const Frame& F, int l) {
    const Params& P = *F.P; unsigned char* ws = P.ws + opaque_zero(); const int tid = F.tid, lane = F.lane, r32 = lane & 31, h = lane >> 5;
    LAS unsigned char* lds = F.lds; LAS float* red = (LAS float*)(lds + HM_END);
    hm_init_tables(lds, tid);
    const bf16_t* H2B = (const bf16_t*)(ws + CTL_H2) + (size_t)l * SEQ * 64;
    const float* w3 = P.in[I_FW3] + (size_t)l * 64 * 2048;
    f32x2* spec = (f32x2*)(ws + WS_S);
    const float min_decay = logf(0.01f) / 1.5f, max_decay = logf(0.01f) / 0.3f;
    for (int it = F.bid; it < 256; it += F.G) {
        const int o = it >> 7, c0 = (it & 127) * 4;
        { const int row = tid >> 6, j = tid & 63;
          *(LAS unsigned short*)(lds + HM_W3L + row * HM_FRS + j * 2) = f2bf(w3[(size_t)j * 2048 + (o * 2 + (row >> 2)) * 512 + c0 + (row & 3)]);
#pragma unroll
          for (int k = 0; k < 3; ++k) { const int e = tid + 512 * k; *(LAS unsigned short*)(lds + HM_W3L + (8 + (e >> 6)) * HM_FRS + (e & 63) * 2) = 0; } }
        __syncthreads();
        bf16x8 wA[4];
#pragma unroll
        for (int ks = 0; ks < 4; ++ks) wA[ks] = hm_ld2(lds + HM_W3L + r32 * HM_FRS + (16 * ks + 8 * h) * 2, 8);
        float dl[4];
#pragma unroll
        for (int cc = 0; cc < 4; ++cc) dl[cc] = fabsf(min_decay + (max_decay - min_decay) * ((float)(c0 + cc) / 511.f));
        float ss[4] = {0.f, 0.f, 0.f, 0.f};
#pragma unroll 2
        for (int tt = F.wave; tt < 64; tt += 8) {
            const int t = 32 * tt + r32;
            const bf16_t* hp = H2B + (size_t)t * 64 + 8 * h;
            f32x16 d;
#pragma unroll
            for (int r = 0; r < 16; ++r) d[r] = 0.f;
            bf16x8 hb[4];
#pragma unroll
            for (int ks = 0; ks < 4; ++ks) hb[ks] = *(const bf16x8*)(hp + 16 * ks);
#pragma unroll
            for (int ks = 0; ks < 4; ++ks) d = HM_MFMA(wA[ks], hb[ks], d);
            const float tn = (float)t / (float)(SEQ - 1);
#pragma unroll
            for (int cc = 0; cc < 4; ++cc) {
                float v = d[cc] * expf(-tn * dl[cc]);
                const float other = __shfl_xor(v, 32);
                LAS unsigned char* PR = lds + HM_STG + cc * (64 * HM_RS);
                int n;
                if (t == 0) { if (h == 0) { v += other; n = 0; } else { v = 0.f; n = 2048; } }
                else n = h ? 4096 - t : t;
                *(LAS unsigned short*)(PR + (n >> 6) * HM_RS + (n & 63) * 2) = f2bf(v);
                ss[cc] += v * v;
            }
        }
#pragma unroll
        for (int cc = 0; cc < 4; ++cc) ss[cc] = wave_sum(ss[cc]);
        if (lane == 0) *(LAS f32x4*)(red + F.wave * 4) = (f32x4){ss[0], ss[1], ss[2], ss[3]};
        __syncthreads();
        {
            const int cc = F.wave & 3, c = c0 + cc;
            float tot = 0.f;
#pragma unroll
            for (int w = 0; w < 8; ++w) tot += red[w * 4 + cc];
            const float scale = rsqrtf(tot + RMS_EPS) * (1.f / 4096.f);
            const float dd = P.in[I_HYD][(l * 2 + o) * 512 + c] * (1.f / 4096.f);
            hm_spec_wave(lds, lane, cc, F.wave >> 2, scale, dd, spec + (size_t)(o * 512 + c) * 4096);
        }
        __syncthreads();
    }
}

__device__ __forceinline__ int hm_addr(int ch, int pl, int t) { return ((ch * 2 + pl) * 32 + (t >> 6)) * HM_RS + (t & 63) * 2; }
template <int MODE> __device__ __forceinline__ void hm_elem_pass(const Frame& F, LAS unsigned char* lds, const bf16_t* HY, int b0, int coff, const float* cw, const float* cb, bf16_t* outp, int c0) {
    const int tid = F.tid, b = tid >> 8, t0 = (tid & 255) * 8;
    const bf16_t* rp = HY + ((size_t)(coff >> 3) * MTOK + (size_t)(b0 + b) * SEQ + t0) * 8;
    u32x4 x[10];
    const u32x4 z4 = {0u, 0u, 0u, 0u};
    x[0] = (t0 > 0) ? *(const u32x4*)(rp - 8) : z4;
#pragma unroll
    for (int i = 0; i < 8; ++i) x[1 + i] = *(const u32x4*)(rp + 8 * i);
    x[9] = (t0 + 8 < SEQ) ? *(const u32x4*)(rp + 64) : z4;
    u32x4 res[8];
#pragma unroll
    for (int kp = 0; kp < 4; ++kp) {
        const float wl0 = cw[coff + 2 * kp], wl1 = cw[1536 + coff + 2 * kp], wl2 = cw[2 * 1536 + coff + 2 * kp], bl = cb[coff + 2 * kp];
        const float wh0 = cw[coff + 2 * kp + 1], wh1 = cw[1536 + coff + 2 * kp + 1], wh2 = cw[2 * 1536 + coff + 2 * kp + 1], bh = cb[coff + 2 * kp + 1];
        float lo[8], hi[8];
#pragma unroll
        for (int i = 0; i < 8; ++i) {
            lo[i] = bflo(x[i][kp]) * wl0 + bflo(x[i + 1][kp]) * wl1 + bflo(x[i + 2][kp]) * wl2 + bl;
            hi[i] = bfhi(x[i][kp]) * wh0 + bfhi(x[i + 1][kp]) * wh1 + bfhi(x[i + 2][kp]) * wh2 + bh;
        }
        if (MODE != 0) {
            const u32x4 pl = *(const LAS u32x4*)(lds + HM_STG + hm_addr(2 * kp, b, t0)), ph = *(const LAS u32x4*)(lds + HM_STG + hm_addr(2 * kp + 1, b, t0));
#pragma unroll
            for (int i = 0; i < 4; ++i) { lo[2 * i] *= bflo(pl[i]); lo[2 * i + 1] *= bfhi(pl[i]); hi[2 * i] *= bflo(ph[i]); hi[2 * i + 1] *= bfhi(ph[i]); }
        }
        res[2 * kp] = (u32x4){pk2(lo[0], lo[1]), pk2(lo[2], lo[3]), pk2(lo[4], lo[5]), pk2(lo[6], lo[7])};
        res[2 * kp + 1] = (u32x4){pk2(hi[0], hi[1]), pk2(hi[2], hi[3]), pk2(hi[4], hi[5]), pk2(hi[6], hi[7])};
    }
    if (MODE == 2) {
#pragma unroll
        for (int i = 0; i < 8; ++i) {
            u32x4 w;
#pragma unroll
            for (int kp = 0; kp < 4; ++kp) {
                const unsigned a = res[2 * kp][i >> 1], c = res[2 * kp + 1][i >> 1];
                w[kp] = (i & 1) ? ((a >> 16) | (c & 0xffff0000u)) : ((a & 0xffffu) | (c << 16));
            }
            *(u32x4*)(outp + ((size_t)(b0 + b) * SEQ + t0 + i) * 512 + c0) = w;
        }
    } else {
#pragma unroll
        for (int k = 0; k < 8; ++k) *(LAS u32x4*)(lds + HM_STG + hm_addr(k, b, t0)) = res[k];
    }
    __syncthreads();
}
__device__ __forceinline__ void p2_gate_prep(const Frame& F, int l) {
    const Params& P = *F.P; unsigned char* ws = P.ws + opaque_zero();
    const int gw = F.bid * 8 + F.wave, NGW = F.G * 8, lane = F.lane;
    LAS float* scr = (LAS float*)(F.lds + F.wave * 16640);
    const float wmax = __builtin_bit_cast(float, ((const unsigned*)(ws + CTL_BAR))[CTLW_GWMAX + 16 * l]);
    const float wscale = wmax > 0.f ? 127.f / wmax : 0.f;
    const float* w_in = P.in[I_WIN] + (size_t)l * DM * INC; const float* n1g = P.in[I_N1G] + l * DM;
    for (int it = gw; it < 48 * 16; it += NGW) { const int cb = it / 16, kb = it % 16;
        transpose_item_i8(w_in, INC, 64 * kb, NMAIN + 64 * cb, ws + W_IN + (size_t)NMAIN * DM * 2, DM, 64 * cb, n1g, wscale, scr, lane); }
}
__device__ __forceinline__ void gate_rows_i8(const Frame& F, int wv, int nw, size_t rowss_off) {
    const Params& P = *F.P; unsigned char* ws = P.ws + opaque_zero(); const int lane = F.lane;
    const float* rowss = (const float*)(ws + rowss_off); float* fct = (float*)(ws + CTL_FCTA);
    for (int m0 = wv; m0 < MTOK; m0 += 4 * nw) {
        u32x4 v[4][2];
#pragma unroll
        for (int r = 0; r < 4; ++r) { const int m = m0 + r * nw; if (m < MTOK) { const u32x4* xr = (const u32x4*)(ws + WS_XB + (size_t)m * DM * 2) + lane; v[r][0] = xr[0]; v[r][1] = xr[64]; } }
#pragma unroll
        for (int r = 0; r < 4; ++r) { const int m = m0 + r * nw; if (m < MTOK) {
            float f[16];
#pragma unroll
            for (int h = 0; h < 2; ++h) { const u32x4 w = v[r][h]; f[8 * h + 0] = bflo(w.x); f[8 * h + 1] = bfhi(w.x); f[8 * h + 2] = bflo(w.y); f[8 * h + 3] = bfhi(w.y);
                f[8 * h + 4] = bflo(w.z); f[8 * h + 5] = bfhi(w.z); f[8 * h + 6] = bflo(w.w); f[8 * h + 7] = bfhi(w.w); }
            float mx = 0.f;
#pragma unroll
            for (int e = 0; e < 16; ++e) mx = fmaxf(mx, fabsf(f[e]));
#pragma unroll
            for (int o = 32; o > 0; o >>= 1) mx = fmaxf(mx, __shfl_xor(mx, o));
            const float sc = mx > 0.f ? 127.f / mx : 0.f;
            u32x2* o8 = (u32x2*)(ws + WS_XB8 + (size_t)m * DM) + lane;
#pragma unroll
            for (int h = 0; h < 2; ++h)
                o8[64 * h] = (u32x2){pack_b0(q8(f[8 * h] * sc), q8(f[8 * h + 1] * sc), q8(f[8 * h + 2] * sc), q8(f[8 * h + 3] * sc)), pack_b0(q8(f[8 * h + 4] * sc), q8(f[8 * h + 5] * sc), q8(f[8 * h + 6] * sc), q8(f[8 * h + 7] * sc))};
            if (lane == 0) { const f32x4 q = *(const f32x4*)(rowss + (size_t)m * 4);
                *(f32x4*)(fct + (size_t)m * 4) = (f32x4){rsqrtf(((q[0] + q[1]) + (q[2] + q[3])) * (1.f / DM) + RMS_EPS) * mx * (1.f / 127.f), 0.f, 0.f, 0.f}; }
        } }
    }
}
__device__ __forceinline__ void p5_prep(const Frame& F, int l) {
    const Params& P = *F.P; unsigned char* ws = P.ws + opaque_zero();
    gate_rows_i8(F, F.bid * 8 + F.wave, F.G * 8, WS_ROWSSB);
    const float wmax = __builtin_bit_cast(float, ((const unsigned*)(ws + CTL_BAR))[CTLW_W13MAX + 16 * l]);
    const float sc = wmax > 0.f ? 127.f / wmax : 0.f;
    const u32x4* src = (const u32x4*)(ws + W_13); u32x2* dst = (u32x2*)(ws + W_IN);
    const int gt = F.bid * NTHREADS + F.tid, NGT = F.G * NTHREADS;
    constexpr int TOT = 2 * DFF * DM / 8;
    for (int i0 = gt; i0 < TOT; i0 += 4 * NGT) {
        u32x4 v[4];
#pragma unroll
        for (int j = 0; j < 4; ++j) { const int i = i0 + j * NGT; if (i < TOT) v[j] = src[i]; }
#pragma unroll
        for (int j = 0; j < 4; ++j) { const int i = i0 + j * NGT; if (i < TOT) {
            const u32x4 w = v[j];
            dst[i] = (u32x2){pack_b0(q8(bflo(w.x) * sc), q8(bfhi(w.x) * sc), q8(bflo(w.y) * sc), q8(bfhi(w.y) * sc)), pack_b0(q8(bflo(w.z) * sc), q8(bfhi(w.z) * sc), q8(bflo(w.w) * sc), q8(bfhi(w.w) * sc))}; } }
    }
}
__device__ __forceinline__ void hyena_phase(const Frame& F, int l) {
    const Params& P = *F.P; unsigned char* ws = P.ws + opaque_zero(); const int tid = F.tid;
    LAS unsigned char* lds = F.lds;
    hm_init_tables(lds, tid);
    const bf16_t* HY = (const bf16_t*)(ws + G_HY); bf16_t* OB = (bf16_t*)(ws + WS_OB);
    const f32x2* spec = (const f32x2*)(ws + WS_S);
    const float* cw = P.in[I_CONVW] + (size_t)l * 3 * 1536; const float* cb = P.in[I_CONVB] + (size_t)l * 1536;
    for (int it = F.bid; it < 256; it += F.G) {
        const int combo = (it & 7) * 4 + (it >> 6), bp = combo >> 3, cg = (combo & 7) * 8 + ((it >> 3) & 7), b0 = 2 * bp, c0 = 8 * cg;
        hm_elem_pass<0>(F, lds, HY, b0, c0, cw, cb, nullptr, c0);
        hm_conv_wave(lds, F.lane, F.wave, spec + (size_t)(c0 + F.wave) * 4096);
        __syncthreads();
        hm_elem_pass<1>(F, lds, HY, b0, 512 + c0, cw, cb, nullptr, c0);
        hm_conv_wave(lds, F.lane, F.wave, spec + (size_t)(512 + c0 + F.wave) * 4096);
        __syncthreads();
        hm_elem_pass<2>(F, lds, HY, b0, 1024 + c0, cw, cb, OB, c0);
    }
}

template <int KW, int DV, bool WINDOW>
__device__ __forceinline__ void attn_core(LAS unsigned char* lds, int tid, const bf16_t* Qg, int ldq, const bf16_t* Kb, int ldk, const bf16_t* Vb, int ldv,
                                          int q0, int t_lo, int t_hi, float m_init, float l_init, int kcol, f32x16 (&o)[DV / 32], float& m_out, float& l_out) {
    constexpr int KSTR = (KW + 8) * 2, VSTR = (DV == 128) ? 320 : 192, KCH = KW / 8, VCH = DV / 8, NK = 64 * KCH / NTHREADS, NV = 64 * VCH / NTHREADS;
    constexpr int KBUF = 64 * KSTR, VBUF = 64 * VSTR, VOFF = 2 * KBUF;
    const int lane = tid & 63, wave = tid >> 6, w4 = wave & 3, r32 = lane & 31, h = lane >> 5;
    const int qrow = q0 + 32 * w4 + r32;
    bf16x8 qf[4];
#pragma unroll
    for (int ds = 0; ds < 4; ++ds) qf[ds] = *(const bf16x8*)(Qg + (size_t)qrow * ldq + 16 * ds + 8 * h);
#pragma unroll
    for (int db = 0; db < DV / 32; ++db)
#pragma unroll
        for (int r = 0; r < 16; ++r) o[db][r] = 0.f;
    float m = m_init, l = l_init;
    u32x4 kreg[NK], vreg[NV];
    auto kload = [&](int t) {
#pragma unroll
        for (int i = 0; i < NK; ++i) { const int c = tid + NTHREADS * i, row = c / KCH, ch = c % KCH; kreg[i] = *(const u32x4*)(Kb + (size_t)(64 * t + row) * ldk + ch * 8); }
    };
    auto vload = [&](int t) {
#pragma unroll
        for (int i = 0; i < NV; ++i) { const int c = tid + NTHREADS * i, row = c / VCH, ch = c % VCH; vreg[i] = *(const u32x4*)(Vb + (size_t)(64 * t + row) * ldv + ch * 8); }
    };
    auto kstore = [&](int buf) {
#pragma unroll
        for (int i = 0; i < NK; ++i) { const int c = tid + NTHREADS * i, row = c / KCH, ch = c % KCH; *(LAS u32x4*)(lds + buf * KBUF + row * KSTR + ch * 16) = kreg[i]; }
    };
    auto vstore = [&](int buf) {
#pragma unroll
        for (int i = 0; i < NV; ++i) { const int c = tid + NTHREADS * i, row = c / VCH, ch = c % VCH; *(LAS u32x4*)(lds + VOFF + buf * VBUF + row * VSTR + ch * 16) = vreg[i]; }
    };
    auto qk = [&](int buf, f32x16& S0, f32x16& S1) {
#pragma unroll
        for (int r = 0; r < 16; ++r) { S0[r] = 0.f; S1[r] = 0.f; }
        const LAS unsigned char* kb = lds + buf * KBUF + r32 * KSTR + (kcol + 8 * h) * 2;
#pragma unroll
        for (int ds = 0; ds < 4; ++ds) {
            const bf16x8 k0 = *(const LAS bf16x8*)(kb + ds * 32);
            const bf16x8 k1 = *(const LAS bf16x8*)(kb + 32 * KSTR + ds * 32);
            S0 = __builtin_amdgcn_mfma_f32_32x32x16_bf16(k0, qf[ds], S0, 0, 0, 0);
            S1 = __builtin_amdgcn_mfma_f32_32x32x16_bf16(k1, qf[ds], S1, 0, 0, 0);
        }
    };
    kload(t_lo); vload(t_lo); kstore(0); vstore(0);
    if (t_lo < t_hi) kload(t_lo + 1);
    __syncthreads();
    f32x16 Sa0, Sa1, Sb0, Sb1;
    qk(0, Sa0, Sa1);
    if (t_lo < t_hi) kstore(1);
    __syncthreads();
    auto step = [&](int t, f32x16& S0, f32x16& S1, f32x16& N0, f32x16& N1) {
        const int i = t - t_lo, vcur = i & 1, knext = (i + 1) & 1;
        if (t + 2 <= t_hi) kload(t + 2);
        if (t + 1 <= t_hi) { vload(t + 1); qk(knext, N0, N1); }
        if (WINDOW) {
            const int kbase = 64 * t + 4 * h - qrow;
#pragma unroll
            for (int r = 0; r < 16; ++r) {
                const int d0 = kbase + (r & 3) + 8 * (r >> 2), d1 = d0 + 32;
                if (d0 > 128 || d0 < -128) S0[r] = -1e30f;
                if (d1 > 128 || d1 < -128) S1[r] = -1e30f;
            }
        }
        float mx0 = fmaxf(fmaxf(S0[0], S0[1]), S0[2]), mx1 = fmaxf(fmaxf(S1[0], S1[1]), S1[2]);
#pragma unroll
        for (int r = 3; r < 15; r += 2) { mx0 = fmaxf(fmaxf(mx0, S0[r]), S0[r + 1]); mx1 = fmaxf(fmaxf(mx1, S1[r]), S1[r + 1]); }
        float mx = fmaxf(fmaxf(mx0, S0[15]), fmaxf(mx1, S1[15]));
        mx = fmaxf(mx, __shfl_xor(mx, 32));
        if (__any(mx > m + 6.0f)) {
            const float mnew = fmaxf(m, mx);
            const float alpha = __builtin_amdgcn_exp2f(m - mnew);
            m = mnew; l *= alpha;
#pragma unroll
            for (int db = 0; db < DV / 32; ++db)
#pragma unroll
                for (int r = 0; r < 16; ++r) o[db][r] *= alpha;
        }
        float ps0 = 0.f, ps1 = 0.f, ps2 = 0.f, ps3 = 0.f;
#pragma unroll
        for (int r = 0; r < 16; r += 2) {
            S0[r] = __builtin_amdgcn_exp2f(S0[r] - m); S0[r + 1] = __builtin_amdgcn_exp2f(S0[r + 1] - m); S1[r] = __builtin_amdgcn_exp2f(S1[r] - m); S1[r + 1] = __builtin_amdgcn_exp2f(S1[r + 1] - m);
            ps0 += S0[r]; ps1 += S0[r + 1]; ps2 += S1[r]; ps3 += S1[r + 1];
        }
        l += (ps0 + ps1) + (ps2 + ps3);
        bf16x8 pf[2][2];
#pragma unroll
        for (int s = 0; s < 2; ++s) {
            u32x4 w0, w1;
            w0.x = pk2(S0[8 * s + 0], S0[8 * s + 1]); w0.y = pk2(S0[8 * s + 2], S0[8 * s + 3]); w0.z = pk2(S0[8 * s + 4], S0[8 * s + 5]); w0.w = pk2(S0[8 * s + 6], S0[8 * s + 7]);
            w1.x = pk2(S1[8 * s + 0], S1[8 * s + 1]); w1.y = pk2(S1[8 * s + 2], S1[8 * s + 3]); w1.z = pk2(S1[8 * s + 4], S1[8 * s + 5]); w1.w = pk2(S1[8 * s + 6], S1[8 * s + 7]);
            pf[0][s] = __builtin_bit_cast(bf16x8, w0); pf[1][s] = __builtin_bit_cast(bf16x8, w1);
        }
        const LAS unsigned char* vb = lds + VOFF + vcur * VBUF + (4 * h + ((lane & 15) >> 2)) * VSTR + (16 * ((lane >> 4) & 1) + 4 * (lane & 3)) * 2;
#pragma unroll
        for (int kh = 0; kh < 2; ++kh)
#pragma unroll
            for (int s = 0; s < 2; ++s)
#pragma unroll
                for (int db = 0; db < DV / 32; ++db) {
                    const LAS unsigned char* p = vb + (32 * kh + 16 * s) * VSTR + db * 64;
                    const s16x4 lo4 = __builtin_amdgcn_ds_read_tr16_b64_v4i16((LAS s16x4*)p);
                    const s16x4 hi4 = __builtin_amdgcn_ds_read_tr16_b64_v4i16((LAS s16x4*)(p + 8 * VSTR));
                    const bf16x8 vf = {lo4[0], lo4[1], lo4[2], lo4[3], hi4[0], hi4[1], hi4[2], hi4[3]};
                    o[db] = __builtin_amdgcn_mfma_f32_32x32x16_bf16(vf, pf[kh][s], o[db], 0, 0, 0);
                }
        if (t + 2 <= t_hi) kstore(i & 1);
        if (t + 1 <= t_hi) vstore((i + 1) & 1);
        __syncthreads();
    };
    int t = t_lo;
    for (; t + 1 <= t_hi; t += 2) { step(t, Sa0, Sa1, Sb0, Sb1); step(t + 1, Sb0, Sb1, Sa0, Sa1); }
    if (t <= t_hi) step(t, Sa0, Sa1, Sb0, Sb1);
    m_out = m; l_out = l;
}

constexpr int ATT_CMB = 75776;
template <int WHICH> __device__ __forceinline__ void attn_phase(const Frame& F, int l) {
    const Params& P = *F.P; unsigned char* ws = P.ws + opaque_zero(); const int tid = F.tid, lane = F.lane, wave = F.wave, g = wave >> 2, w4 = wave & 3, r32 = lane & 31, h = lane >> 5;
    if constexpr (WHICH == 0) {
        const bf16_t* QC = (const bf16_t*)(ws + WS_QC); const bf16_t* KC = (const bf16_t*)(ws + G_KC); const bf16_t* VC = (const bf16_t*)(ws + G_VC); bf16_t* OC = (bf16_t*)(ws + WS_QC);
        const float lam = ((const float*)(ws + CTL_LAM))[l];
        const float lam_init = 0.8f - 0.6f * expf(-0.3f * (float)l);
        const float* subln = P.in[I_SUBLN] + l * 128;
        for (int u = F.bid; u < 512; u += F.G) {
            const int b = u >> 6, head = (u >> 4) & 3, qblk = u & 15, q0 = qblk * 128;
            const size_t rb = (size_t)b * SEQ;
            f32x16 o[4]; float m, lsum;
            attn_core<128, 128, false>(F.lds, tid, QC + rb * 512 + head * 128 + g * 64, 512, KC + rb * 512 + head * 128, 512, VC + rb * 512 + head * 128, 512,
                                       q0, 0, 31, -1e30f, 0.f, g * 64, o, m, lsum);
            lsum += __shfl_xor(lsum, 32);
            const float inv = 1.f / lsum;
            LAS f32x4* cmb = (LAS f32x4*)(F.lds + ATT_CMB);
            if (g == 1) {
#pragma unroll
                for (int db = 0; db < 4; ++db)
#pragma unroll
                    for (int rq = 0; rq < 4; ++rq) cmb[((w4 * 16 + db * 4 + rq) * 64) + lane] = (f32x4){o[db][4 * rq] * inv, o[db][4 * rq + 1] * inv, o[db][4 * rq + 2] * inv, o[db][4 * rq + 3] * inv};
            }
            __syncthreads();
            if (g == 0 && !F.dry) {
                float ss = 0.f;
#pragma unroll
                for (int db = 0; db < 4; ++db)
#pragma unroll
                    for (int rq = 0; rq < 4; ++rq) {
                        const f32x4 o2 = cmb[((w4 * 16 + db * 4 + rq) * 64) + lane];
#pragma unroll
                        for (int i = 0; i < 4; ++i) { const float v = o[db][4 * rq + i] * inv - lam * o2[i]; o[db][4 * rq + i] = v; ss += v * v; }
                    }
                ss += __shfl_xor(ss, 32);
                const float rn = rsqrtf(ss * (1.f / 128.f) + RMS_EPS) * (1.f - lam_init);
                const int qrow = q0 + 32 * w4 + r32;
                bf16_t* op = OC + (rb + qrow) * 512 + head * 128;
#pragma unroll
                for (int db = 0; db < 4; ++db)
#pragma unroll
                    for (int rp = 0; rp < 2; ++rp) {
                        u32x2 w[2];
#pragma unroll
                        for (int k = 0; k < 2; ++k) { const int rq = 2 * rp + k, d = 32 * db + 8 * rq + 4 * h; const f32x4 sg = *(const f32x4*)(subln + d);
                            w[k].x = pk2(o[db][4 * rq] * rn * sg[0], o[db][4 * rq + 1] * rn * sg[1]); w[k].y = pk2(o[db][4 * rq + 2] * rn * sg[2], o[db][4 * rq + 3] * rn * sg[3]); }
                        { auto r = __builtin_amdgcn_permlane32_swap(w[0].x, w[1].x, false, false); w[0].x = r[0]; w[1].x = r[1]; }
                        { auto r = __builtin_amdgcn_permlane32_swap(w[0].y, w[1].y, false, false); w[0].y = r[0]; w[1].y = r[1]; }
                        *(u32x4*)(op + 32 * db + 16 * rp + 8 * h) = (u32x4){w[0].x, w[0].y, w[1].x, w[1].y};
                    }
            }
        }
    }
    if constexpr (WHICH == 1) {
        const bf16_t* QA = (const bf16_t*)(ws + WS_QA); const bf16_t* KA = (const bf16_t*)(ws + G_KA); const bf16_t* VA = (const bf16_t*)(ws + G_VA); bf16_t* OA = (bf16_t*)(ws + WS_QA);
        const float* sink = P.in[I_SINK] + l * 8;
        for (int u = F.bid; u < 512; u += F.G) {
            const int b = u >> 6, kvh = (u >> 5) & 1, qblk = (u >> 1) & 15, hp = u & 1, q0 = qblk * 128;
            const int qh = kvh * 4 + hp * 2 + g;
            const size_t rb = (size_t)b * SEQ;
            int t_lo = (q0 - 128) / 64; if (t_lo < 0) t_lo = 0;
            int t_hi = (q0 + 255) / 64; if (t_hi > 31) t_hi = 31;
            f32x16 o[2]; float m, lsum;
            attn_core<64, 64, true>(F.lds, tid, QA + rb * 512 + qh * 64, 512, KA + rb * 128 + kvh * 64, 128, VA + rb * 128 + kvh * 64, 128,
                                    q0, t_lo, t_hi, sink[qh] * LOG2E, (h == 0) ? 1.f : 0.f, 0, o, m, lsum);
            lsum += __shfl_xor(lsum, 32);
            const float inv = 1.f / lsum;
            const int qrow = q0 + 32 * w4 + r32;
            bf16_t* op = OA + (rb + qrow) * 512 + qh * 64;
            if (!F.dry)
#pragma unroll
            for (int db = 0; db < 2; ++db)
#pragma unroll
                for (int rp = 0; rp < 2; ++rp) {
                    u32x2 w[2];
#pragma unroll
                    for (int k = 0; k < 2; ++k) { const int rq = 2 * rp + k;
                        w[k].x = pk2(o[db][4 * rq] * inv, o[db][4 * rq + 1] * inv); w[k].y = pk2(o[db][4 * rq + 2] * inv, o[db][4 * rq + 3] * inv); }
                    { auto r = __builtin_amdgcn_permlane32_swap(w[0].x, w[1].x, false, false); w[0].x = r[0]; w[1].x = r[1]; }
                    { auto r = __builtin_amdgcn_permlane32_swap(w[0].y, w[1].y, false, false); w[0].y = r[0]; w[1].y = r[1]; }
                    *(u32x4*)(op + 32 * db + 16 * rp + 8 * h) = (u32x4){w[0].x, w[0].y, w[1].x, w[1].y};
                }
        }
    }
}

__device__ __forceinline__ void p1_inproj(const Frame& F, int l) {
    const Params& P = *F.P; unsigned char* ws = P.ws + opaque_zero();
    pg8::Gemm g{(const bf16_t*)(ws + WS_XB), (const bf16_t*)(ws + W_IN), MTOK, NMAIN, DM, 0, 0};
    pg8::StaticOrder S; S.init(MTOK, NMAIN, F.G, F.bid);
    EpiInProj E{nullptr, (const float*)(ws + WS_ROWSSA), (const unsigned*)(ws + CTL_COS), (const unsigned*)(ws + CTL_SIN) + l * 128,
                (bf16_t*)(ws + WS_QA), (bf16_t*)(ws + G_KA), (bf16_t*)(ws + G_VA), (bf16_t*)(ws + WS_QC), (bf16_t*)(ws + G_KC), (bf16_t*)(ws + G_VC), (bf16_t*)(ws + G_HY)};
    pg8::Acc acc;
    {
        const int U = (MTOK / 256) * (NMAIN / 256), R = (U + F.G - 1) / F.G; int ns = R * F.G - U, si = F.bid - (F.G - ns);
        if (ns == 0) { ns = F.G; si = F.bid; }
        if (si >= 0) gate_rows_i8(F, si * 8 + F.wave, ns * 8, WS_ROWSSA);
        __syncthreads();
    }
    pg8::gemm_phase<EpiInProj, pg8::StaticOrder, true, true, true>(F.lds, F.tid, g, S, E, acc);
}
__device__ __forceinline__ void p3_merge(const Frame& F, int l) {
    const Params& P = *F.P; unsigned char* ws = P.ws + opaque_zero();
    pg8::ChainOrder3 S; S.S.init(MTOK, DM, F.G, F.bid);
    {
        pg8::Gemm g{(const bf16_t*)(ws + WS_XB8), (const bf16_t*)(ws + W_IN + (size_t)NMAIN * DM * 2), MTOK, DM, DM, 0, (size_t)DM * DM};
        EpiGate E{nullptr, F.tid, (const float*)(ws + CTL_FCTA), __builtin_bit_cast(float, ((const unsigned*)(ws + CTL_BAR))[CTLW_GWMAX + 16 * l]) * (1.f / 127.f), (u32x4*)(ws + WS_G)};
        pg8::Acc acc;
        pg8::gemm_phase<EpiGate, pg8::ChainOrder3, true, true, true, false, true>(F.lds, F.tid, g, S, E, acc);
    }
    {
        pg8::Gemm g{(const bf16_t*)(ws + WS_QA), (const bf16_t*)(ws + W_OA), MTOK, DM, 512, (size_t)16 * MiB, (size_t)DM * 512 * 2};
        EpiMerge E{F.tid, (const u32x4*)(ws + WS_G), (bf16_t*)(ws + WS_S)};
        pg8::Acc acc;
        pg8::gemm_phase<EpiMerge, pg8::ChainOrder3, true, true, true>(F.lds, F.tid, g, S, E, acc);
    }
}
__device__ __forceinline__ void p4_wout(const Frame& F, int l) {
    const Params& P = *F.P; unsigned char* ws = P.ws + opaque_zero();
    pg8::Gemm g{(const bf16_t*)(ws + WS_S), (const bf16_t*)(ws + W_OUT), MTOK, DM, DM, 0, 0};
    pg8::StaticOrder S; S.init(MTOK, DM, F.G, F.bid);
    EpiResid<false> E{(bf16_t*)(ws + WS_XB), P.out, (float*)(ws + WS_ROWSSB), F.dry, (LAS float*)(F.lds + pg8::STAGE_BYTES), F.tid};
    pg8::Acc acc;
    pg8::gemm_phase<EpiResid<false>, pg8::StaticOrder, true, true, true>(F.lds, F.tid, g, S, E, acc);
}
__device__ __forceinline__ void p5_ffn_up(const Frame& F, int l) {
    const Params& P = *F.P; unsigned char* ws = P.ws + opaque_zero();
    pg8::Gemm g{(const bf16_t*)(ws + WS_XB8), (const bf16_t*)(ws + W_IN), MTOK, 2 * DFF, DM, 0, 0};
    pg8::TailSplitOrder S; S.init(MTOK, 2 * DFF, F.G, F.bid);
    EpiSwiGLU E{nullptr, (const float*)(ws + CTL_FCTA), __builtin_bit_cast(float, ((const unsigned*)(ws + CTL_BAR))[CTLW_W13MAX + 16 * l]) * (1.f / 127.f), (bf16_t*)(ws + WS_G), F.dry && (P.pad == 12)};
    pg8::Acc acc;
    pg8::gemm_phase<EpiSwiGLU, pg8::TailSplitOrder, true, true, true, true, true>(F.lds, F.tid, g, S, E, acc);
}
template <int L> __device__ __forceinline__ void p6_ffn_down(const Frame& F) {
    const Params& P = *F.P; unsigned char* ws = P.ws + opaque_zero();
    pg8::Gemm g{(const bf16_t*)(ws + WS_G), (const bf16_t*)(ws + W_2), MTOK, DM, DFF, 0, 0};
    pg8::StaticOrder S; S.init(MTOK, DM, F.G, F.bid);
    constexpr bool FINAL = (L + 1 >= DEPTH);
    EpiResid<FINAL> E{(bf16_t*)(ws + WS_XB), P.out, (float*)(ws + WS_ROWSSA), F.dry, (LAS float*)(F.lds + pg8::STAGE_BYTES), F.tid};
    pg8::Acc acc;
    pg8::gemm_phase<EpiResid<FINAL>, pg8::StaticOrder, true, true, true>(F.lds, F.tid, g, S, E, acc);
}

constexpr int PH_PER_LAYER = 8, NPHASE = PH_PER_LAYER * DEPTH;
#define PH_IN(k) (P.lo <= (k) && (k) < P.hi)
#define PH_FRAME() do { int t_ = threadIdx.x; asm volatile("" : "+v"(t_)); F.tid = t_; F.lane = t_ & 63; F.wave = __builtin_amdgcn_readfirstlane(t_ >> 6); \
                        int b_ = blockIdx.x; asm volatile("" : "+s"(b_)); F.bid = b_; } while (0)
#define PH_SEAM(k) do { if (PH_IN(k) && PH_IN((k) + 1)) { if (P.coop) { xcd_barrier(xbar); if (P.pad == 11) xcd_barrier(xbar); } } __syncthreads(); } while (0)
#define PH_RUN(code, call) do { const int nrep_ = (P.pad == (code)) ? 2 : 1; for (int rep_ = 0; rep_ < nrep_; ++rep_) { PH_FRAME(); F.dry = (rep_ + 1 < nrep_); call; __syncthreads(); } } while (0)
template <int L> __device__ __forceinline__ void run_layer(Frame& F, const Params& P, cg::grid_group& grid, const XcdBarrier& xbar) {
    constexpr int B = PH_PER_LAYER * L;
    if (PH_IN(B + 0)) { PH_RUN(1, (p0_weights(F, L), (L == 0 ? p0_misc(F) : (void)0))); }
    PH_SEAM(B + 0);
    if (PH_IN(B + 1)) { PH_RUN(2, spectra_phase(F, L)); PH_RUN(3, p1_inproj(F, L)); }
    PH_SEAM(B + 1);
    if (PH_IN(B + 2)) { PH_RUN(13, p2_gate_prep(F, L)); PH_RUN(4, hyena_phase(F, L)); PH_RUN(5, attn_phase<0>(F, L)); PH_RUN(6, attn_phase<1>(F, L)); }
    PH_SEAM(B + 2);
    if (PH_IN(B + 3)) { PH_RUN(7, p3_merge(F, L)); }
    PH_SEAM(B + 3);
    if (PH_IN(B + 4)) { PH_RUN(8, p4_wout(F, L)); }
    PH_SEAM(B + 4);
    if (PH_IN(B + 5)) { PH_RUN(14, p5_prep(F, L)); }
    PH_SEAM(B + 5);
    if (PH_IN(B + 6)) { PH_RUN((P.pad == 12 ? 12 : 9), p5_ffn_up(F, L)); }
    PH_SEAM(B + 6);
    if (PH_IN(B + 7)) { PH_RUN(10, p6_ffn_down<L>(F)); }
    PH_SEAM(B + 7);
}
__global__ void __launch_bounds__(NTHREADS, 2) mega_fwd(Params P) {
    extern __shared__ __attribute__((aligned(16))) unsigned char lds_raw[];
    cg::grid_group grid = cg::this_grid();
    Frame F;
    F.lds = (LAS unsigned char*)lds_raw;
    F.G = gridDim.x; F.P = &P;
    volatile LAS unsigned* bst = (volatile LAS unsigned*)(F.lds + LDS_BARST);
    if (threadIdx.x < 4) bst[threadIdx.x] = 0u;
    __syncthreads();
    XcdBarrier xbar; xbar.bar = (unsigned*)(P.ws + CTL_BAR); xbar.x = 0; xbar.st = bst;
    if (P.coop) xbar = xcd_barrier_post((unsigned*)(P.ws + CTL_BAR), bst);
    if (P.coop == 2) grid.sync();
    run_layer<0>(F, P, grid, xbar);
    run_layer<1>(F, P, grid, xbar);
}

#ifndef PROBE_CODE
#define PROBE_CODE 0
#endif
#ifndef N_LAUNCH_MODE
#define N_LAUNCH_MODE 1
#endif
extern "C" void kernel_launch(void* const* d_in, const int* in_sizes, int n_in, void* d_out, int out_size, void* d_ws, size_t ws_size, hipStream_t stream) {
    static int grid = 0;
    if (grid == 0) {
        int dev = 0, cus = 0, per_cu = 0;
        if (hipGetDevice(&dev) != hipSuccess || hipDeviceGetAttribute(&cus, hipDeviceAttributeMultiprocessorCount, dev) != hipSuccess) { fprintf(stderr, "kernel_launch: device query failed\n"); grid = -1; return; }
        if (hipFuncSetAttribute((const void*)mega_fwd, hipFuncAttributeMaxDynamicSharedMemorySize, LDS_BYTES) != hipSuccess) { fprintf(stderr, "kernel_launch: hipFuncSetAttribute failed\n"); grid = -1; return; }
        if (hipOccupancyMaxActiveBlocksPerMultiprocessor(&per_cu, (const void*)mega_fwd, NTHREADS, LDS_BYTES) != hipSuccess || per_cu < 1) { fprintf(stderr, "kernel_launch: occupancy query failed (%d)\n", per_cu); per_cu = 1; }
        (void)hipGetLastError();
        if (per_cu > 1) per_cu = 1;
        grid = cus * per_cu;
        if (n_in != 31 || ws_size < WS_END) fprintf(stderr, "kernel_launch: unexpected n_in %d / ws_size %zu (need %zu)\n", n_in, ws_size, (size_t)WS_END);
    }
    if (grid < 0) return;
    Params p{};
    for (int i = 0; i < 31; ++i) p.in[i] = (const float*)d_in[i];
    p.out = (float*)d_out; p.ws = (unsigned char*)d_ws;
#if N_LAUNCH_MODE == 1
    p.lo = 0; p.hi = NPHASE; p.coop = 1; p.pad = PROBE_CODE;
    if (hipMemsetAsync((char*)d_ws + CTL_BAR, 0, CTL_BAR_BYTES, stream) != hipSuccess) { fprintf(stderr, "kernel_launch: memset of barrier words failed\n"); return; }
    void* args[] = {&p};
    hipError_t e = hipLaunchCooperativeKernel((const void*)mega_fwd, dim3(grid), dim3(NTHREADS), args, LDS_BYTES, stream);
    if (e != hipSuccess) fprintf(stderr, "cooperative launch failed: %s (grid %d)\n", hipGetErrorString(e), grid);
#else
    for (int ph = 0; ph < NPHASE; ++ph) {
        p.lo = ph; p.hi = ph + 1; p.coop = 0;
        hipLaunchKernelGGL(mega_fwd, dim3(grid), dim3(NTHREADS), LDS_BYTES, stream, p);
    }
#endif
}
```

Baseline: 1.470 ms.

## Fuse int8 row quantization into residual epilogues and use per-column weight scales

Residual GEMM epilogues now also compute per-row absmax, exchange partial row stats across column tiles through global slots and a spin counter, and write int8-quantized activations plus scale factors directly. This removes the separate p5_prep phase and a grid barrier, and skips gate_rows_i8 in the in-projection when the grid matches the tile count. Weight quantization moves to per-column scales loaded into LDS for the gate and SwiGLU epilogues, and the per-layer gate-weight and W13 requantization passes are dropped. The cost is an intra-phase cross-workgroup spin wait, which depends on every tile of a row block being resident, plus extra epilogue work.

```diff
diff --git a/kernel.hip b/kernel.hip
--- a/kernel.hip
+++ b/kernel.hip
@@ -33,7 +33,7 @@
 constexpr size_t CTL_TW = 768 * 1024 + 256;
 constexpr size_t CTL_H2 = 1 * MiB;
 constexpr size_t CTL_BAR = 2 * MiB;
-constexpr size_t CTL_BAR_BYTES = 32768;
+constexpr size_t CTL_BAR_BYTES = 40960;
 constexpr int LDS_BARST = LDS_BYTES - 64;
 constexpr size_t WS_W = 4 * MiB;
 constexpr size_t W_IN = WS_W;
@@ -52,7 +52,11 @@
 constexpr size_t CTL_FCTA = 3 * MiB + 512 * 1024;
 constexpr size_t WS_ROWSSA = 2 * MiB + 512 * 1024;
 constexpr size_t WS_ROWSSB = 3 * MiB;
-constexpr size_t WS_END = 255 * MiB;
+constexpr size_t WS_END = 255 * MiB + 512 * 1024;
+constexpr size_t CTL_CS = 3 * MiB + 768 * 1024;
+constexpr size_t CS_IN = CTL_CS, CS_G = CTL_CS + 16384, CS_13 = CTL_CS + 32768;
+constexpr int CTLW_XQCNT = 8192;
+constexpr size_t WS_XSLOT = 255 * MiB;
 constexpr int CTLW_W13MAX = 4096 + 256;
 constexpr int CTLW_GWMAX = 4096;
 static_assert(W_2 + (size_t)DM * DFF * 2 <= WS_XB, "weights fit");
@@ -95,6 +99,7 @@
 
 namespace pg8 {
 constexpr int BM = 256, BK = 64, HALF = 128, HTB = HALF * BK * 2, STAGE_BYTES = 8 * HTB, NXCD = 8, WGM = 8;
+constexpr int CS_OFF = STAGE_BYTES + 4096 + 8192;
 constexpr int RS_OFF = STAGE_BYTES + 4096;
 __host__ __device__ __forceinline__ int lds_byte(int r, int c) { const int st = (r >> 4) * 2 + (c >> 5), rr = r & 15, cc = c & 31, ob = rr * 64 + cc * 2; return st * 1024 + (ob ^ (((ob >> 9) & 1) << 5)); }
 __host__ __device__ __forceinline__ void stage_rc(int b, int& R, int& C) { const int st = b / 1024, sb = b % 1024, swz = sb ^ (((sb >> 9) & 1) << 5); R = (st >> 1) * 16 + swz / 64; C = (st & 1) * 32 + (swz % 64) / 2; }
@@ -166,10 +171,12 @@
 #define PG8_ZERO_ACC() do { _Pragma("unroll") for (int a = 0; a < 2; ++a) _Pragma("unroll") for (int b = 0; b < 2; ++b) _Pragma("unroll") for (int m = 0; m < 4; ++m) _Pragma("unroll") for (int n = 0; n < 2; ++n) acc[a][b][m][n] = (f32x4){0.f, 0.f, 0.f, 0.f}; } while (0)
 #define PG8_RS_LOAD(un, par) do { if constexpr (Epi::RS_LDS) { if (wc == 0) { _Pragma("unroll") for (int _a = 0; _a < 2; ++_a) \
         __builtin_amdgcn_global_load_lds((const unsigned*)(E.rowss + (size_t)((un).pm * 256 + _a * 128 + wr * 64 + lane) * 4), (LAS unsigned*)(lds + RS_OFF + (par) * 4096 + wr * 2048 + _a * 1024), 16, 0, 0); } } } while (0)
+#define PG8_CS_LOAD(un, par) do { if constexpr (Epi::CS_LDS) { if (wid == 1) \
+        __builtin_amdgcn_global_load_lds((const unsigned*)(E.cs_ptr(un) + 4 * lane), (LAS unsigned*)(lds + CS_OFF + (par) * 1024), 16, 0, 0); } } while (0)
     Unit cur, nxt; int ui = 0;
     if (!S.next(0, cur)) return;
     if (ZERO) PG8_ZERO_ACC();
-    PG8_RS_LOAD(cur, 0);
+    PG8_RS_LOAD(cur, 0); PG8_CS_LOAD(cur, 0);
     bf16x8 At[4][2], B0[2][2], B1[2][2];
     const char* cA = (const char*)g.A + (size_t)cur.sub * g.sA + (size_t)cur.pm * tstep; const char* cB = (const char*)g.Bt + (size_t)cur.sub * g.sB + (size_t)cur.pn * tstep;
     if constexpr (SP2) {
@@ -225,11 +232,12 @@
         }
         if constexpr (ALIGN_EPI) { if (wr == 0) PG8_BAR; }
         if constexpr (Epi::RS_LDS) E.rsl = (LAS const float*)(lds + RS_OFF + (ui & 1) * 4096 + wr * 2048);
+        if constexpr (Epi::CS_LDS) E.csl = (LAS const float*)(lds + CS_OFF + (ui & 1) * 1024);
         const bool keep = E(acc, cur, wr, wc, fr, fq);
         if (!has_next) break;
         if (!keep) PG8_ZERO_ACC();
         cur = nxt; cA = nA; cB = nB; ++ui;
-        PG8_RS_LOAD(cur, ui & 1);
+        PG8_RS_LOAD(cur, ui & 1); PG8_CS_LOAD(cur, ui & 1);
         if constexpr (ALIGN_EPI) { if (wr == 1) PG8_BAR; }
     }
     PG8_WAIT_V(0);
@@ -247,11 +255,26 @@
 #undef PG8_SCHED
 #undef PG8_ZERO_ACC
 #undef PG8_RS_LOAD
-}
-}
-
+#undef PG8_CS_LOAD
+}
+}
+
+#define XB_TMO      128
+#define XB_XCNT(j)  (256  + 64 * (j))
+#define XB_XSUB(j)  (1280 + 64 * (j))
+#define XB_XGEN(j)  (2304 + 64 * (j))
+#define XB_TOP      3328
+#define XB_TOPGEN   3392
+#define XCD_BAR_WORDS 3456
+#define XB_SPIN_CAP (1u << 18)
+__device__ __forceinline__ unsigned xb_ld(unsigned* p)              { return __hip_atomic_load(p, __ATOMIC_RELAXED, __HIP_MEMORY_SCOPE_AGENT); }
+__device__ __forceinline__ unsigned xb_add(unsigned* p, unsigned v) { return __hip_atomic_fetch_add(p, v, __ATOMIC_RELAXED, __HIP_MEMORY_SCOPE_AGENT); }
+__device__ __forceinline__ unsigned xb_xcc_id() { return (unsigned)__builtin_amdgcn_s_getreg((3 << 11) | 20) & 0xFu; }
+#define XB_SPIN(cond, bar) do { unsigned _sp = 0; while (cond) { __builtin_amdgcn_s_sleep(1); \
+    if ((++_sp & 255u) == 0u) { if (xb_ld(&(bar)[XB_TMO])) break; if (_sp > XB_SPIN_CAP) { atomicAdd(&(bar)[XB_TMO], 1u); break; } } } } while (0)
+__device__ __forceinline__ unsigned q8(float t) { return __builtin_bit_cast(unsigned, __builtin_amdgcn_fmed3f(t, -127.f, 127.f) + 12582912.f); }
 struct EpiInProj {
-    static constexpr bool PERM = true, RS_LDS = true;
+    static constexpr bool PERM = true, RS_LDS = true, CS_LDS = false;
     LAS const float* rsl;
     const float* rowss; const unsigned* csT; const unsigned* gp;
     bf16_t *QA, *KA, *VA, *QC, *KC, *VC, *HY;
@@ -341,24 +364,30 @@
     return __builtin_amdgcn_perm(__builtin_amdgcn_perm(u3, u2, 0x0c0c0400u), __builtin_amdgcn_perm(u1, u0, 0x0c0c0400u), 0x05040100u);
 }
 struct EpiGate {
-    static constexpr bool PERM = true, RS_LDS = true;
-    LAS const float* rsl;
-    int tid; const float* rowss; float wk; u32x4* scr0;
+    static constexpr bool PERM = true, RS_LDS = true, CS_LDS = true;
+    LAS const float* rsl; LAS const float* csl;
+    int tid; const float* rowss; const float* cs; u32x4* scr0;
+    __device__ __forceinline__ const float* cs_ptr(const pg8::Unit& u) const { return cs + u.sub * DM + u.pn * 256; }
     __device__ __forceinline__ bool operator()(pg8::Acc& acc, const pg8::Unit& u, int wr, int wc, int fr, int fq) const {
         u32x4* scr = scr0 + ((size_t)(u.pm * 4 + u.pn) * 3 + u.sub) * 8 * 512 + tid;
         float rs8[8];
 #pragma unroll
         for (int k = 0; k < 8; ++k) rs8[k] = rsl[(k >> 2) * 256 + ((k & 3) * 16 + fr) * 4];
+        f32x4 cq[2][2];
+#pragma unroll
+        for (int bj = 0; bj < 2; ++bj)
+#pragma unroll
+            for (int n = 0; n < 2; ++n) cq[bj][n] = *(const LAS f32x4*)(csl + bj * 128 + wc * 32 + 8 * fq + 4 * n) * (-LOG2E);
 #pragma unroll
         for (int ai = 0; ai < 2; ++ai)
 #pragma unroll
             for (int m = 0; m < 4; ++m) {
-                const float rs = rs8[ai * 4 + m] * (-LOG2E * wk);
+                const float rs = rs8[ai * 4 + m];
                 unsigned pw[4];
 #pragma unroll
                 for (int bj = 0; bj < 2; ++bj) {
                     const pg8::i32x4v i0 = __builtin_bit_cast(pg8::i32x4v, acc[ai][bj][m][0]), i1 = __builtin_bit_cast(pg8::i32x4v, acc[ai][bj][m][1]);
-                    const f32x4 v0 = {(float)i0[0], (float)i0[1], (float)i0[2], (float)i0[3]}, v1 = {(float)i1[0], (float)i1[1], (float)i1[2], (float)i1[3]};
+                    const f32x4 v0 = (f32x4){(float)i0[0], (float)i0[1], (float)i0[2], (float)i0[3]} * cq[bj][0], v1 = (f32x4){(float)i1[0], (float)i1[1], (float)i1[2], (float)i1[3]} * cq[bj][1];
                     pw[bj * 2] = pack_b0(gate_q(v0[0] * rs), gate_q(v0[1] * rs), gate_q(v0[2] * rs), gate_q(v0[3] * rs));
                     pw[bj * 2 + 1] = pack_b0(gate_q(v1[0] * rs), gate_q(v1[1] * rs), gate_q(v1[2] * rs), gate_q(v1[3] * rs));
                 }
@@ -370,7 +399,7 @@
 };
 __device__ __forceinline__ float ub(unsigned w, int k) { return (float)((w >> (8 * k)) & 0xffu); }
 struct EpiMerge {
-    static constexpr bool PERM = true, RS_LDS = false;
+    static constexpr bool PERM = true, RS_LDS = false, CS_LDS = false;
     static constexpr int PD = MERGE_PD;
     int tid; const u32x4* scr0; bf16_t* merged;
     __device__ __forceinline__ bool operator()(pg8::Acc& acc, const pg8::Unit& u, int wr, int wc, int fr, int fq) const {
@@ -406,16 +435,18 @@
 };
 
 template <bool FINAL> struct EpiResid {
-    static constexpr bool PERM = true, RS_LDS = false;
+    static constexpr bool PERM = true, RS_LDS = false, CS_LDS = false;
     bf16_t* xb; float* xout; float* rowss; bool dry; LAS float* red; int tid;
+    unsigned char* xq; float* fct; unsigned long long* xslot; unsigned* xcnt; unsigned* bar; unsigned want;
     __device__ __forceinline__ bool operator()(pg8::Acc& acc, const pg8::Unit& u, int wr, int wc, int fr, int fq) const {
         if (dry) return false;
+        const bool qz = !FINAL && xq != nullptr;
 #pragma unroll
         for (int ai = 0; ai < 2; ++ai)
 #pragma unroll
             for (int m = 0; m < 4; ++m) {
                 const int row = u.pm * 256 + ai * 128 + wr * 64 + m * 16 + fr;
-                float ss = 0.f;
+                float ss = 0.f, am = 0.f;
 #pragma unroll
                 for (int bj = 0; bj < 2; ++bj) {
                     const size_t off = (size_t)row * DM + u.pn * 256 + bj * 128 + wc * 32 + 8 * fq;
@@ -429,14 +460,45 @@
                         *(u32x4*)(xb + off) = w;
                         const float r[8] = {bflo(w.x), bfhi(w.x), bflo(w.y), bfhi(w.y), bflo(w.z), bfhi(w.z), bflo(w.w), bfhi(w.w)};
 #pragma unroll
-                        for (int i = 0; i < 8; ++i) ss += r[i] * r[i];
+                        for (int i = 0; i < 8; ++i) { ss += r[i] * r[i]; am = fmaxf(am, fabsf(r[i])); }
+                        acc[ai][bj][m][0] = (f32x4){r[0], r[1], r[2], r[3]}; acc[ai][bj][m][1] = (f32x4){r[4], r[5], r[6], r[7]};
                     }
                 }
-                if (!FINAL) { ss += __shfl_xor(ss, 16); ss += __shfl_xor(ss, 32); if (fq == 0) red[(ai * 128 + wr * 64 + m * 16 + fr) * 4 + wc] = ss; }
+                if (!FINAL) { ss += __shfl_xor(ss, 16); ss += __shfl_xor(ss, 32); am = fmaxf(am, __shfl_xor(am, 16)); am = fmaxf(am, __shfl_xor(am, 32));
+                    if (fq == 0) { const int rl = ai * 128 + wr * 64 + m * 16 + fr; red[rl * 4 + wc] = ss; red[1024 + rl * 4 + wc] = am; } }
             }
         if (!FINAL) {
             asm volatile("s_waitcnt lgkmcnt(0)" ::: "memory"); __builtin_amdgcn_s_barrier(); asm volatile("" ::: "memory");
-            if (tid < 256) { const f32x4 p = *(const LAS f32x4*)(red + tid * 4); rowss[(size_t)(u.pm * 256 + tid) * 4 + u.pn] = (p[0] + p[1]) + (p[2] + p[3]); }
+            if (tid < 256) { const f32x4 p = *(const LAS f32x4*)(red + tid * 4); const float st = (p[0] + p[1]) + (p[2] + p[3]);
+                rowss[(size_t)(u.pm * 256 + tid) * 4 + u.pn] = st;
+                if (qz) { const f32x4 a = *(const LAS f32x4*)(red + 1024 + tid * 4); const float at = fmaxf(fmaxf(a[0], a[1]), fmaxf(a[2], a[3]));
+                    __hip_atomic_store(xslot + (size_t)(u.pm * 256 + tid) * 4 + u.pn, ((unsigned long long)__builtin_bit_cast(unsigned, at) << 32) | __builtin_bit_cast(unsigned, st), __ATOMIC_RELAXED, __HIP_MEMORY_SCOPE_AGENT); } }
+            if (qz) {
+                asm volatile("s_waitcnt vmcnt(0)" ::: "memory");
+                if (tid < 256 && (tid & 63) == 0) (void)xb_add(xcnt + 16 * u.pm, 1u);
+                if (tid == 0) XB_SPIN(xb_ld(xcnt + 16 * u.pm) < want, bar);
+                asm volatile("s_waitcnt vmcnt(0) lgkmcnt(0)" ::: "memory"); __builtin_amdgcn_s_barrier(); asm volatile("" ::: "memory");
+                if (tid < 256) {
+                    const unsigned long long* sl = xslot + (size_t)(u.pm * 256 + tid) * 4; float st[4], at[4];
+#pragma unroll
+                    for (int t = 0; t < 4; ++t) { const unsigned long long w = __hip_atomic_load(sl + t, __ATOMIC_RELAXED, __HIP_MEMORY_SCOPE_AGENT); st[t] = __builtin_bit_cast(float, (unsigned)w); at[t] = __builtin_bit_cast(float, (unsigned)(w >> 32)); }
+                    const float amax = fmaxf(fmaxf(at[0], at[1]), fmaxf(at[2], at[3]));
+                    red[2048 + tid] = amax > 0.f ? 127.f / amax : 0.f;
+                    if (u.pn == 0) *(f32x4*)(fct + (size_t)(u.pm * 256 + tid) * 4) = (f32x4){rsqrtf(((st[0] + st[1]) + (st[2] + st[3])) * (1.f / DM) + RMS_EPS) * amax * (1.f / 127.f), 0.f, 0.f, 0.f};
+                }
+                asm volatile("s_waitcnt lgkmcnt(0)" ::: "memory"); __builtin_amdgcn_s_barrier(); asm volatile("" ::: "memory");
+#pragma unroll
+                for (int ai = 0; ai < 2; ++ai)
+#pragma unroll
+                    for (int m = 0; m < 4; ++m) {
+                        const int rl = ai * 128 + wr * 64 + m * 16 + fr; const float sc = red[2048 + rl];
+#pragma unroll
+                        for (int bj = 0; bj < 2; ++bj) {
+                            const f32x4 v0 = acc[ai][bj][m][0] * sc, v1 = acc[ai][bj][m][1] * sc;
+                            *(u32x2*)(xq + (size_t)(u.pm * 256 + rl) * DM + u.pn * 256 + bj * 128 + wc * 32 + 8 * fq) = (u32x2){pack_b0(q8(v0[0]), q8(v0[1]), q8(v0[2]), q8(v0[3])), pack_b0(q8(v1[0]), q8(v1[1]), q8(v1[2]), q8(v1[3]))};
+                        }
+                    }
+            }
             asm volatile("s_waitcnt lgkmcnt(0)" ::: "memory"); __builtin_amdgcn_s_barrier(); asm volatile("" ::: "memory");
         }
         return false;
@@ -444,14 +506,20 @@
 };
 
 struct EpiSwiGLU {
-    static constexpr bool PERM = true, RS_LDS = true;
-    LAS const float* rsl;
-    const float* rowss; float wk; bf16_t* act; bool dry;
+    static constexpr bool PERM = true, RS_LDS = true, CS_LDS = true;
+    LAS const float* rsl; LAS const float* csl;
+    const float* rowss; const float* cs; bf16_t* act; bool dry;
+    __device__ __forceinline__ const float* cs_ptr(const pg8::Unit& u) const { return cs + u.pn * 256; }
     __device__ __forceinline__ bool operator()(pg8::Acc& acc, const pg8::Unit& u, int wr, int wc, int fr, int fq) const {
         if (dry) return false;
         float rs8[8];
 #pragma unroll
-        for (int k = 0; k < 8; ++k) rs8[k] = rsl[(k >> 2) * 256 + ((k & 3) * 16 + fr) * 4] * wk;
+        for (int k = 0; k < 8; ++k) rs8[k] = rsl[(k >> 2) * 256 + ((k & 3) * 16 + fr) * 4];
+        f32x4 cq[2][2];
+#pragma unroll
+        for (int bj = 0; bj < 2; ++bj)
+#pragma unroll
+            for (int n = 0; n < 2; ++n) cq[bj][n] = *(const LAS f32x4*)(csl + bj * 128 + wc * 32 + 8 * fq + 4 * n);
 #pragma unroll
         for (int ai = 0; ai < 2; ++ai) {
             if (u.half == 2 - ai) continue;
@@ -465,7 +533,7 @@
                     const pg8::i32x4v ia = __builtin_bit_cast(pg8::i32x4v, acc[ai][0][m][n]), ib = __builtin_bit_cast(pg8::i32x4v, acc[ai][1][m][n]);
 #pragma unroll
                     for (int i = 0; i < 4; ++i) {
-                        const float a = (float)ia[i] * rstd, b = (float)ib[i] * rstd;
+                        const float a = (float)ia[i] * (rstd * cq[0][n][i]), b = (float)ib[i] * (rstd * cq[1][n][i]);
                         o[4 * n + i] = a * __builtin_amdgcn_rcpf(1.f + __builtin_amdgcn_exp2f(-a * LOG2E)) * b;
                     }
                 }
@@ -477,19 +545,6 @@
     }
 };
 
-#define XB_TMO      128
-#define XB_XCNT(j)  (256  + 64 * (j))
-#define XB_XSUB(j)  (1280 + 64 * (j))
-#define XB_XGEN(j)  (2304 + 64 * (j))
-#define XB_TOP      3328
-#define XB_TOPGEN   3392
-#define XCD_BAR_WORDS 3456
-#define XB_SPIN_CAP (1u << 18)
-__device__ __forceinline__ unsigned xb_ld(unsigned* p)              { return __hip_atomic_load(p, __ATOMIC_RELAXED, __HIP_MEMORY_SCOPE_AGENT); }
-__device__ __forceinline__ unsigned xb_add(unsigned* p, unsigned v) { return __hip_atomic_fetch_add(p, v, __ATOMIC_RELAXED, __HIP_MEMORY_SCOPE_AGENT); }
-__device__ __forceinline__ unsigned xb_xcc_id() { return (unsigned)__builtin_amdgcn_s_getreg((3 << 11) | 20) & 0xFu; }
-#define XB_SPIN(cond, bar) do { unsigned _sp = 0; while (cond) { __builtin_amdgcn_s_sleep(1); \
-    if ((++_sp & 255u) == 0u) { if (xb_ld(&(bar)[XB_TMO])) break; if (_sp > XB_SPIN_CAP) { atomicAdd(&(bar)[XB_TMO], 1u); break; } } } } while (0)
 struct XcdBarrier { unsigned* bar; unsigned x; volatile LAS unsigned* st; };
 __device__ __forceinline__ XcdBarrier xcd_barrier_post(unsigned* bar, volatile LAS unsigned* st) {
     XcdBarrier b; b.bar = bar; b.x = xb_xcc_id(); b.st = st;
@@ -538,6 +593,7 @@
     __syncthreads();
 }
 
+#define FUSE_XQ(F) ((F).G == (MTOK / 256) * (DM / 256))
 struct Frame {
     LAS unsigned char* lds;
     int tid, lane, wave, G, bid;
@@ -568,7 +624,6 @@
     asm volatile("s_waitcnt lgkmcnt(0)" ::: "memory");
     return mx;
 }
-__device__ __forceinline__ unsigned q8(float t) { return __builtin_bit_cast(unsigned, __builtin_amdgcn_fmed3f(t, -127.f, 127.f) + 12582912.f); }
 __device__ __forceinline__ float absmax_item(const float* W, int N, int k0, int n0, const float* gain, int lane) {
     float mx = 0.f;
 #pragma unroll
@@ -601,6 +656,58 @@
         const unsigned lo = pack_b0(q8(s[0 * 65]), q8(s[1 * 65]), q8(s[2 * 65]), q8(s[3 * 65])), hi = pack_b0(q8(s[4 * 65]), q8(s[5 * 65]), q8(s[6 * 65]), q8(s[7 * 65]));
         *(u32x2*)(WT8 + (size_t)(drow0 + n) * K + k0 + 8 * c) = (u32x2){lo, hi}; }
     asm volatile("s_waitcnt lgkmcnt(0)" ::: "memory");
+}
+__device__ __forceinline__ void colgroup_i8(const Frame& F, const float* W, int N, int n0, unsigned char* WT8, int drow_lo, int drow_hi, const float* gain, float* cscale) {
+    LAS float* scr = (LAS float*)(F.lds + F.wave * 16640);
+    LAS float* cmx = (LAS float*)(F.lds + 8 * 16640);
+    const int lane = F.lane, wave = F.wave;
+    float cm[4] = {0.f, 0.f, 0.f, 0.f};
+#pragma unroll 1
+    for (int b = 0; b < 2; ++b) { const int k0 = 64 * (2 * wave + b);
+#pragma unroll
+        for (int h = 0; h < 2; ++h) {
+            f32x4 v[8];
+#pragma unroll
+            for (int i = 0; i < 8; ++i) { const int kk = 4 * (8 * h + i) + (lane >> 4); v[i] = *(const f32x4*)(W + (size_t)(k0 + kk) * N + n0 + 4 * (lane & 15)); }
+#pragma unroll
+            for (int i = 0; i < 8; ++i) { const int kk = 4 * (8 * h + i) + (lane >> 4); const float g = fabsf(gain[k0 + kk]);
+#pragma unroll
+                for (int j = 0; j < 4; ++j) cm[j] = fmaxf(cm[j], g * fabsf(v[i][j])); }
+        }
+    }
+#pragma unroll
+    for (int j = 0; j < 4; ++j) { cm[j] = fmaxf(cm[j], __shfl_xor(cm[j], 16)); cm[j] = fmaxf(cm[j], __shfl_xor(cm[j], 32)); }
+    if (lane < 16) *(LAS f32x4*)(cmx + wave * 64 + 4 * lane) = (f32x4){cm[0], cm[1], cm[2], cm[3]};
+    asm volatile("s_waitcnt lgkmcnt(0)" ::: "memory"); __syncthreads();
+    f32x4 mxv = *(const LAS f32x4*)(cmx + 4 * (lane & 15));
+#pragma unroll
+    for (int w = 1; w < 8; ++w) { const f32x4 t = *(const LAS f32x4*)(cmx + w * 64 + 4 * (lane & 15)); mxv = (f32x4){fmaxf(mxv[0], t[0]), fmaxf(mxv[1], t[1]), fmaxf(mxv[2], t[2]), fmaxf(mxv[3], t[3])}; }
+    float sc[4];
+#pragma unroll
+    for (int j = 0; j < 4; ++j) sc[j] = mxv[j] > 0.f ? 127.f / mxv[j] : 0.f;
+    if (wave == 0 && lane < 16) {
+#pragma unroll
+        for (int j = 0; j < 4; ++j) { const int n = 4 * lane + j; cscale[n < 32 ? drow_lo + n : drow_hi + n - 32] = mxv[j] * (1.f / 127.f); } }
+#pragma unroll 1
+    for (int b = 0; b < 2; ++b) { const int k0 = 64 * (2 * wave + b);
+#pragma unroll
+        for (int h = 0; h < 2; ++h) {
+            f32x4 v[8];
+#pragma unroll
+            for (int i = 0; i < 8; ++i) { const int kk = 4 * (8 * h + i) + (lane >> 4); v[i] = __builtin_nontemporal_load((const f32x4*)(W + (size_t)(k0 + kk) * N + n0 + 4 * (lane & 15))); }
+#pragma unroll
+            for (int i = 0; i < 8; ++i) { const int kk = 4 * (8 * h + i) + (lane >> 4); const float g = gain[k0 + kk];
+                LAS float* d = scr + kk * 65 + 4 * (lane & 15); d[0] = v[i][0] * (g * sc[0]); d[1] = v[i][1] * (g * sc[1]); d[2] = v[i][2] * (g * sc[2]); d[3] = v[i][3] * (g * sc[3]); }
+        }
+        asm volatile("s_waitcnt lgkmcnt(0)" ::: "memory");
+        const int c = lane & 7;
+#pragma unroll
+        for (int j = 0; j < 8; ++j) { const int n = (lane >> 3) + 8 * j; const LAS float* s = scr + (8 * c) * 65 + n;
+            const unsigned lo = pack_b0(q8(s[0 * 65]), q8(s[1 * 65]), q8(s[2 * 65]), q8(s[3 * 65])), hi = pack_b0(q8(s[4 * 65]), q8(s[5 * 65]), q8(s[6 * 65]), q8(s[7 * 65]));
+            *(u32x2*)(WT8 + (size_t)(n < 32 ? drow_lo + n : drow_hi + n - 32) * DM + k0 + 8 * c) = (u32x2){lo, hi}; }
+        asm volatile("s_waitcnt lgkmcnt(0)" ::: "memory");
+    }
+    __syncthreads();
 }
 __device__ __forceinline__ int inproj_base(int g) {
     if (g < 8) return 64 * g;
@@ -618,16 +725,19 @@
     unsigned char* ws = P.ws + opaque_zero();
     const float* w_in = P.in[I_WIN] + (size_t)l * DM * INC;
     const float* n1g = P.in[I_N1G] + l * DM; const float* n2g = P.in[I_N2G] + l * DM;
-    constexpr int N1 = 60 * 16, N2 = 48 * 16, N3 = 3 * 128, N4 = 256, N5 = 2 * 44 * 16, N6 = 44 * 16;
+    constexpr int NCG = 48 + 88;
+    for (int it = F.G - 1 - F.bid; it < NCG; it += F.G) {
+        if (it < 48) colgroup_i8(F, w_in, INC, NMAIN + 64 * it, ws + W_IN + (size_t)NMAIN * DM * 2, 64 * it, 64 * it + 32, n1g, (float*)(ws + CS_G));
+        else { const int r = it - 48, which = r / 44, c = 64 * (r % 44), d0 = 256 * (c >> 7) + 128 * which + (c & 127);
+            colgroup_i8(F, P.in[which ? I_FFW3 : I_FFW1] + (size_t)l * DM * DFF, DFF, c, ws + W_13, d0, d0 + 32, n2g, (float*)(ws + CS_13)); }
+    }
+    constexpr int N1 = 60 * 16, N2 = 0, N3 = 3 * 128, N4 = 256, N5 = 0, N6 = 44 * 16;
     constexpr int NIT = N1 + N2 + N3 + N4 + N5 + N6;
     for (int it = gw; it < NIT; it += NGW) {
         int r = it;
         if (r < N1) { const int g = r / 16, kb = r % 16; const int d0 = 256 * (g >> 2) + 32 * (g & 3);
             transpose_item(w_in, INC, 64 * kb, inproj_base(g), (bf16_t*)(ws + W_IN), DM, d0, d0 + 128, n1g, scr, F.lane); continue; }
         r -= N1;
-        if (r < N2) { const int cb = r / 16, kb = r % 16;
-            const float mx = absmax_item(w_in, INC, 64 * kb, NMAIN + 64 * cb, n1g, F.lane);
-            if (F.lane == 0) atomicMax((unsigned*)(ws + CTL_BAR) + CTLW_GWMAX + 16 * l, __builtin_bit_cast(unsigned, mx)); continue; }
         r -= N2;
         if (r < N3) { const int w = r / 128, q = r % 128, cb = q / 8, kb = q % 8;
             const float* src = P.in[I_WOA + w] + (size_t)l * 512 * DM;
@@ -636,12 +746,6 @@
         if (r < N4) { const int cb = r / 16, kb = r % 16;
             transpose_item(P.in[I_WOUT] + (size_t)l * DM * DM, DM, 64 * kb, 64 * cb, (bf16_t*)(ws + W_OUT), DM, 64 * cb, 64 * cb + 32, nullptr, scr, F.lane); continue; }
         r -= N4;
-        if (r < N5) { const int which = r / (44 * 16), q = r % (44 * 16), cb = q / 16, kb = q % 16; const int c = 64 * cb;
-            const float* src = P.in[which ? I_FFW3 : I_FFW1] + (size_t)l * DM * DFF; const int d0 = 256 * (c >> 7) + 128 * which + (c & 127);
-            float mx = transpose_item<true>(src, DFF, 64 * kb, c, (bf16_t*)(ws + W_13), DM, d0, d0 + 32, n2g, scr, F.lane);
-#pragma unroll
-            for (int o = 32; o > 0; o >>= 1) mx = fmaxf(mx, __shfl_xor(mx, o));
-            if (F.lane == 0) atomicMax((unsigned*)(ws + CTL_BAR) + CTLW_W13MAX + 16 * l, __builtin_bit_cast(unsigned, mx)); continue; }
         r -= N5;
         { const int cb = r / 44, kb = r % 44;
             transpose_item(P.in[I_FFW2] + (size_t)l * DFF * DM, DM, 64 * kb, 64 * cb, (bf16_t*)(ws + W_2), DFF, 64 * cb, 64 * cb + 32, nullptr, scr, F.lane); }
@@ -661,9 +765,17 @@
         for (int j = 0; j < 4; ++j) { v[j] = __builtin_nontemporal_load(xr + 64 * j); s += v[j][0] * v[j][0] + v[j][1] * v[j][1] + v[j][2] * v[j][2] + v[j][3] * v[j][3]; }
         s = wave_sum(s);
         u32x2* o = (u32x2*)(xb + (size_t)m * DM) + lane;
-#pragma unroll
-        for (int j = 0; j < 4; ++j) { u32x2 w; w.x = pk2(v[j][0], v[j][1]); w.y = pk2(v[j][2], v[j][3]); o[64 * j] = w; }
+        float mx = 0.f; u32x2 wv[4];
+#pragma unroll
+        for (int j = 0; j < 4; ++j) { u32x2 w; w.x = pk2(v[j][0], v[j][1]); w.y = pk2(v[j][2], v[j][3]); o[64 * j] = w; wv[j] = w;
+            mx = fmaxf(mx, fmaxf(fmaxf(fabsf(bflo(w.x)), fabsf(bfhi(w.x))), fmaxf(fabsf(bflo(w.y)), fabsf(bfhi(w.y))))); }
         if (lane < 4) rowssA[(size_t)m * 4 + lane] = (lane == 0) ? s : 0.f;
+#pragma unroll
+        for (int o2 = 32; o2 > 0; o2 >>= 1) mx = fmaxf(mx, __shfl_xor(mx, o2));
+        { const float sc = mx > 0.f ? 127.f / mx : 0.f; unsigned* q = (unsigned*)(ws + WS_XB8 + (size_t)m * DM) + lane;
+#pragma unroll
+          for (int j = 0; j < 4; ++j) q[64 * j] = pack_b0(q8(bflo(wv[j].x) * sc), q8(bfhi(wv[j].x) * sc), q8(bflo(wv[j].y) * sc), q8(bfhi(wv[j].y) * sc));
+          if (lane == 0) *(f32x4*)((float*)(ws + CTL_FCTA) + (size_t)m * 4) = (f32x4){rsqrtf(s * (1.f / DM) + RMS_EPS) * mx * (1.f / 127.f), 0.f, 0.f, 0.f}; }
     }
     unsigned* csT = (unsigned*)(ws + CTL_COS);
     for (int i = gt; i < SEQ * 32; i += NGT) { const int pos = i >> 5, k = i & 31;
@@ -1084,16 +1196,6 @@
     }
     __syncthreads();
 }
-__device__ __forceinline__ void p2_gate_prep(const Frame& F, int l) {
-    const Params& P = *F.P; unsigned char* ws = P.ws + opaque_zero();
-    const int gw = F.bid * 8 + F.wave, NGW = F.G * 8, lane = F.lane;
-    LAS float* scr = (LAS float*)(F.lds + F.wave * 16640);
-    const float wmax = __builtin_bit_cast(float, ((const unsigned*)(ws + CTL_BAR))[CTLW_GWMAX + 16 * l]);
-    const float wscale = wmax > 0.f ? 127.f / wmax : 0.f;
-    const float* w_in = P.in[I_WIN] + (size_t)l * DM * INC; const float* n1g = P.in[I_N1G] + l * DM;
-    for (int it = gw; it < 48 * 16; it += NGW) { const int cb = it / 16, kb = it % 16;
-        transpose_item_i8(w_in, INC, 64 * kb, NMAIN + 64 * cb, ws + W_IN + (size_t)NMAIN * DM * 2, DM, 64 * cb, n1g, wscale, scr, lane); }
-}
 __device__ __forceinline__ void gate_rows_i8(const Frame& F, int wv, int nw, size_t rowss_off) {
     const Params& P = *F.P; unsigned char* ws = P.ws + opaque_zero(); const int lane = F.lane;
     const float* rowss = (const float*)(ws + rowss_off); float* fct = (float*)(ws + CTL_FCTA);
@@ -1123,22 +1225,7 @@
     }
 }
 __device__ __forceinline__ void p5_prep(const Frame& F, int l) {
-    const Params& P = *F.P; unsigned char* ws = P.ws + opaque_zero();
     gate_rows_i8(F, F.bid * 8 + F.wave, F.G * 8, WS_ROWSSB);
-    const float wmax = __builtin_bit_cast(float, ((const unsigned*)(ws + CTL_BAR))[CTLW_W13MAX + 16 * l]);
-    const float sc = wmax > 0.f ? 127.f / wmax : 0.f;
-    const u32x4* src = (const u32x4*)(ws + W_13); u32x2* dst = (u32x2*)(ws + W_IN);
-    const int gt = F.bid * NTHREADS + F.tid, NGT = F.G * NTHREADS;
-    constexpr int TOT = 2 * DFF * DM / 8;
-    for (int i0 = gt; i0 < TOT; i0 += 4 * NGT) {
-        u32x4 v[4];
-#pragma unroll
-        for (int j = 0; j < 4; ++j) { const int i = i0 + j * NGT; if (i < TOT) v[j] = src[i]; }
-#pragma unroll
-        for (int j = 0; j < 4; ++j) { const int i = i0 + j * NGT; if (i < TOT) {
-            const u32x4 w = v[j];
-            dst[i] = (u32x2){pack_b0(q8(bflo(w.x) * sc), q8(bfhi(w.x) * sc), q8(bflo(w.y) * sc), q8(bfhi(w.y) * sc)), pack_b0(q8(bflo(w.z) * sc), q8(bfhi(w.z) * sc), q8(bflo(w.w) * sc), q8(bfhi(w.w) * sc))}; } }
-    }
 }
 __device__ __forceinline__ void hyena_phase(const Frame& F, int l) {
     const Params& P = *F.P; unsigned char* ws = P.ws + opaque_zero(); const int tid = F.tid;
@@ -1371,7 +1458,7 @@
     {
         const int U = (MTOK / 256) * (NMAIN / 256), R = (U + F.G - 1) / F.G; int ns = R * F.G - U, si = F.bid - (F.G - ns);
         if (ns == 0) { ns = F.G; si = F.bid; }
-        if (si >= 0) gate_rows_i8(F, si * 8 + F.wave, ns * 8, WS_ROWSSA);
+        if (si >= 0 && !FUSE_XQ(F)) gate_rows_i8(F, si * 8 + F.wave, ns * 8, WS_ROWSSA);
         __syncthreads();
     }
     pg8::gemm_phase<EpiInProj, pg8::StaticOrder, true, true, true>(F.lds, F.tid, g, S, E, acc);
@@ -1381,7 +1468,7 @@
     pg8::ChainOrder3 S; S.S.init(MTOK, DM, F.G, F.bid);
     {
         pg8::Gemm g{(const bf16_t*)(ws + WS_XB8), (const bf16_t*)(ws + W_IN + (size_t)NMAIN * DM * 2), MTOK, DM, DM, 0, (size_t)DM * DM};
-        EpiGate E{nullptr, F.tid, (const float*)(ws + CTL_FCTA), __builtin_bit_cast(float, ((const unsigned*)(ws + CTL_BAR))[CTLW_GWMAX + 16 * l]) * (1.f / 127.f), (u32x4*)(ws + WS_G)};
+        EpiGate E{nullptr, nullptr, F.tid, (const float*)(ws + CTL_FCTA), (const float*)(ws + CS_G), (u32x4*)(ws + WS_G)};
         pg8::Acc acc;
         pg8::gemm_phase<EpiGate, pg8::ChainOrder3, true, true, true, false, true>(F.lds, F.tid, g, S, E, acc);
     }
@@ -1396,15 +1483,17 @@
     const Params& P = *F.P; unsigned char* ws = P.ws + opaque_zero();
     pg8::Gemm g{(const bf16_t*)(ws + WS_S), (const bf16_t*)(ws + W_OUT), MTOK, DM, DM, 0, 0};
     pg8::StaticOrder S; S.init(MTOK, DM, F.G, F.bid);
-    EpiResid<false> E{(bf16_t*)(ws + WS_XB), P.out, (float*)(ws + WS_ROWSSB), F.dry, (LAS float*)(F.lds + pg8::STAGE_BYTES), F.tid};
+    const bool fuse = FUSE_XQ(F);
+    EpiResid<false> E{(bf16_t*)(ws + WS_XB), P.out, (float*)(ws + WS_ROWSSB), F.dry, (LAS float*)(F.lds + pg8::STAGE_BYTES), F.tid,
+                      fuse ? ws + WS_XB8 : nullptr, (float*)(ws + CTL_FCTA), (unsigned long long*)(ws + WS_XSLOT), (unsigned*)(ws + CTL_BAR) + CTLW_XQCNT, (unsigned*)(ws + CTL_BAR), 16u * (unsigned)(2 * l + 1)};
     pg8::Acc acc;
     pg8::gemm_phase<EpiResid<false>, pg8::StaticOrder, true, true, true>(F.lds, F.tid, g, S, E, acc);
 }
 __device__ __forceinline__ void p5_ffn_up(const Frame& F, int l) {
     const Params& P = *F.P; unsigned char* ws = P.ws + opaque_zero();
-    pg8::Gemm g{(const bf16_t*)(ws + WS_XB8), (const bf16_t*)(ws + W_IN), MTOK, 2 * DFF, DM, 0, 0};
+    pg8::Gemm g{(const bf16_t*)(ws + WS_XB8), (const bf16_t*)(ws + W_13), MTOK, 2 * DFF, DM, 0, 0};
     pg8::TailSplitOrder S; S.init(MTOK, 2 * DFF, F.G, F.bid);
-    EpiSwiGLU E{nullptr, (const float*)(ws + CTL_FCTA), __builtin_bit_cast(float, ((const unsigned*)(ws + CTL_BAR))[CTLW_W13MAX + 16 * l]) * (1.f / 127.f), (bf16_t*)(ws + WS_G), F.dry && (P.pad == 12)};
+    EpiSwiGLU E{nullptr, nullptr, (const float*)(ws + CTL_FCTA), (const float*)(ws + CS_13), (bf16_t*)(ws + WS_G), F.dry && (P.pad == 12)};
     pg8::Acc acc;
     pg8::gemm_phase<EpiSwiGLU, pg8::TailSplitOrder, true, true, true, true, true>(F.lds, F.tid, g, S, E, acc);
 }
@@ -1413,7 +1502,9 @@
     pg8::Gemm g{(const bf16_t*)(ws + WS_G), (const bf16_t*)(ws + W_2), MTOK, DM, DFF, 0, 0};
     pg8::StaticOrder S; S.init(MTOK, DM, F.G, F.bid);
     constexpr bool FINAL = (L + 1 >= DEPTH);
-    EpiResid<FINAL> E{(bf16_t*)(ws + WS_XB), P.out, (float*)(ws + WS_ROWSSA), F.dry, (LAS float*)(F.lds + pg8::STAGE_BYTES), F.tid};
+    const bool fuse = FUSE_XQ(F);
+    EpiResid<FINAL> E{(bf16_t*)(ws + WS_XB), P.out, (float*)(ws + WS_ROWSSA), F.dry, (LAS float*)(F.lds + pg8::STAGE_BYTES), F.tid,
+                      fuse ? ws + WS_XB8 : nullptr, (float*)(ws + CTL_FCTA), (unsigned long long*)(ws + WS_XSLOT), (unsigned*)(ws + CTL_BAR) + CTLW_XQCNT, (unsigned*)(ws + CTL_BAR), 16u * (unsigned)(2 * L + 2)};
     pg8::Acc acc;
     pg8::gemm_phase<EpiResid<FINAL>, pg8::StaticOrder, true, true, true>(F.lds, F.tid, g, S, E, acc);
 }
@@ -1430,14 +1521,13 @@
     PH_SEAM(B + 0);
     if (PH_IN(B + 1)) { PH_RUN(2, spectra_phase(F, L)); PH_RUN(3, p1_inproj(F, L)); }
     PH_SEAM(B + 1);
-    if (PH_IN(B + 2)) { PH_RUN(13, p2_gate_prep(F, L)); PH_RUN(4, hyena_phase(F, L)); PH_RUN(5, attn_phase<0>(F, L)); PH_RUN(6, attn_phase<1>(F, L)); }
+    if (PH_IN(B + 2)) { PH_RUN(4, hyena_phase(F, L)); PH_RUN(5, attn_phase<0>(F, L)); PH_RUN(6, attn_phase<1>(F, L)); }
     PH_SEAM(B + 2);
     if (PH_IN(B + 3)) { PH_RUN(7, p3_merge(F, L)); }
     PH_SEAM(B + 3);
     if (PH_IN(B + 4)) { PH_RUN(8, p4_wout(F, L)); }
     PH_SEAM(B + 4);
-    if (PH_IN(B + 5)) { PH_RUN(14, p5_prep(F, L)); }
-    PH_SEAM(B + 5);
+    if (!FUSE_XQ(F)) { if (PH_IN(B + 5)) { PH_RUN(14, p5_prep(F, L)); } PH_SEAM(B + 5); }
     if (PH_IN(B + 6)) { PH_RUN((P.pad == 12 ? 12 : 9), p5_ffn_up(F, L)); }
     PH_SEAM(B + 6);
     if (PH_IN(B + 7)) { PH_RUN(10, p6_ffn_down<L>(F)); }
```

New measurement: 1.458 ms. About the same (-0.8%).
